# Kernel optimization log

Measured on AMD Instinct MI355X. Metric: run time of the kernel, lower is better.

The kernel has to match this reference:

```python
"""Hybrid diffusion-backbone block: parallel bidirectional retention (RetNet, chunkwise) and gated linear attention (GLA, chunked) branches merged by per-channel sigmoid gates, then a SwiGLU FFN. Both sub-layers use sandwich RMSNorm with adaLN modulation. Context tokens act as an un-noised prefix: their keys/values give the starting scan state of each direction.

Inputs:  x (BATCH, SEQ, D_MODEL) latent tokens; c (BATCH, D_MODEL) conditioning vector;
         ctx (BATCH, CTX_LEN, D_MODEL) context tokens; c_ctx (D_MODEL,) learned context modulation vector;
         per-layer weights stacked on a leading DEPTH axis.
Output:  (BATCH, SEQ, D_MODEL) updated latent stream.
"""
import jax, jax.numpy as jnp
from jax import lax
import numpy as np

D_MODEL = 2048
BATCH = 2
SEQ = 4096
DEPTH = 1

GRID_W = 64
CTX_LEN = 256
RET_HEADS = 4
RET_DK = 256
RET_DV = 256
GLA_HEADS = 4
GLA_DK = 128
GLA_DV = 256
GLA_LOW_RANK = 16
GLA_GATE_NORM = 16.0
CHUNK = 64
D_FF = ((8 * D_MODEL // 3 + 255) // 256) * 256
ROPE_BASE = 10000.0
EPS = 1e-6

RET_QK = RET_HEADS * RET_DK
RET_VW = RET_HEADS * RET_DV
GLA_KW = GLA_HEADS * GLA_DK
GLA_VW = GLA_HEADS * GLA_DV
SPLIT_SIZES = (RET_QK, RET_VW, GLA_KW, GLA_VW, 2 * GLA_LOW_RANK,
               RET_QK, RET_VW, GLA_KW, GLA_VW, D_MODEL, D_MODEL)
N_CTX_COLS = RET_QK + RET_VW + GLA_KW + GLA_VW + 2 * GLA_LOW_RANK
D_IN = sum(SPLIT_SIZES)


def rms_norm(t, w):
    tf = t.astype(jnp.float32)
    return tf * lax.rsqrt(jnp.mean(tf * tf, axis=-1, keepdims=True) + EPS) * w


def split_cols(p, sizes):
    offsets = []
    acc = 0
    for s in sizes[:-1]:
        acc += s
        offsets.append(acc)
    return jnp.split(p, offsets, axis=-1)


def to_heads(t, n_heads):
    b, l, _ = t.shape
    return t.reshape(b, l, n_heads, -1).transpose(0, 2, 1, 3).astype(jnp.float32)


def merge_heads(t):
    b, h, l, d = t.shape
    return t.transpose(0, 2, 1, 3).reshape(b, l, h * d)


def axial_rope_tables(pos_r, pos_c, dk):
    n_f = dk // 4
    inv = ROPE_BASE ** (-jnp.arange(n_f, dtype=jnp.float32) / n_f)
    ang = jnp.concatenate([pos_r[:, None] * inv, pos_c[:, None] * inv], axis=-1)
    return jnp.cos(ang), jnp.sin(ang)


def apply_rope(t, cos, sin):
    half = t.shape[-1] // 2
    t1, t2 = t[..., :half], t[..., half:]
    return jnp.concatenate([t1 * cos - t2 * sin, t1 * sin + t2 * cos], axis=-1)


def head_layer_norm(o):
    mu = jnp.mean(o, axis=-1, keepdims=True)
    var = jnp.mean(jnp.square(o - mu), axis=-1, keepdims=True)
    return (o - mu) * lax.rsqrt(var + EPS)


def head_rms_norm(o):
    return o * lax.rsqrt(jnp.mean(o * o, axis=-1, keepdims=True) + EPS)


def ctx_final_state(k, v, log_a):
    b = jnp.cumsum(log_a, axis=2)
    w = jnp.exp(b[:, :, -1:, :] - b)
    return jnp.einsum('bhjd,bhjv->bhdv', k * w, v)


def chunk_recurrence(q, k, v, log_a, s0, exclusive):
    '''Chunkwise form of S_t = a_t * S_{t-1} + k_t^T v_t, o_t = q_t S_t (inclusive)
    or o_t = q_t (a_t * S_{t-1}) (exclusive). log_a has last dim dk (per-key gate) or 1 (per-head scalar).'''
    bsz, nh, length, _ = q.shape
    dv = v.shape[-1]
    n_chunks = length // CHUNK
    scalar = log_a.shape[-1] == 1
    mask = jnp.tril(jnp.ones((CHUNK, CHUNK), dtype=bool), k=-1 if exclusive else 0)

    def chunks(t):
        return jnp.moveaxis(t.reshape(bsz, nh, n_chunks, CHUNK, t.shape[-1]), 2, 0)

    def step(s, inp):
        qc, kc, vc, ac = inp
        b = jnp.cumsum(ac, axis=2)
        b_last = b[:, :, -1:, :]
        diff = b[:, :, :, None, :] - b[:, :, None, :, :]
        decay = jnp.exp(jnp.where(mask[:, :, None], diff, -jnp.inf))
        if scalar:
            scores = jnp.einsum('bhid,bhjd->bhij', qc, kc) * decay[..., 0]
        else:
            scores = jnp.einsum('bhid,bhjd,bhijd->bhij', qc, kc, decay)
        o = (jnp.einsum('bhij,bhjv->bhiv', scores, vc)
             + jnp.einsum('bhid,bhdv->bhiv', qc * jnp.exp(b), s))
        s_new = (jnp.exp(b_last[:, :, 0, :, None]) * s
                 + jnp.einsum('bhjd,bhjv->bhdv', kc * jnp.exp(b_last - b), vc))
        return s_new, o

    _, o = lax.scan(step, s0, (chunks(q), chunks(k), chunks(v), chunks(log_a)))
    return jnp.moveaxis(o, 0, 2).reshape(bsz, nh, length, dv)


def bidirectional_recurrence(q, k, v, la_f, la_b, kc, vc, lac_f, lac_b):
    '''Forward (inclusive) + backward (exclusive) scans over latent tokens; each direction starts
    from its own direction's final context state. Sequence axis is 2.'''
    flip = lambda t: jnp.flip(t, axis=2)
    s_f = ctx_final_state(kc, vc, lac_f)
    s_b = ctx_final_state(flip(kc), flip(vc), flip(lac_b))
    o_f = chunk_recurrence(q, k, v, la_f, s_f, False)
    o_b = flip(chunk_recurrence(flip(q), flip(k), flip(v), flip(la_b), s_b, True))
    return o_f + o_b


def hybrid_mixer(h, hc, w_in, ret_decay, gla_a_up, gla_a_bias, ret_gn, gla_gn,
                 w_up_ret, w_up_gla, w_out, cos, sin):
    f32 = jnp.float32
    bsz, length, _ = h.shape
    lc = hc.shape[1]
    p = h @ w_in
    pc = hc @ w_in[:, :N_CTX_COLS]
    rk, rv, gk, gv, ga, rq, rg, gq, gg, gate_a, gate_b = split_cols(p, SPLIT_SIZES)
    rkc, rvc, gkc, gvc, gac = split_cols(pc, SPLIT_SIZES[:5])

    log_gamma = -jnp.exp(ret_decay.astype(f32))

    def ret_la(n, d):
        return jnp.broadcast_to(log_gamma[d][None, :, None, None], (bsz, RET_HEADS, n, 1))

    q_r = apply_rope(to_heads(rq, RET_HEADS), cos, sin) * (RET_DK ** -0.5)
    k_r = apply_rope(to_heads(rk, RET_HEADS), cos, sin)
    o_r = bidirectional_recurrence(q_r, k_r, to_heads(rv, RET_HEADS), ret_la(length, 0), ret_la(length, 1),
                                   to_heads(rkc, RET_HEADS), to_heads(rvc, RET_HEADS),
                                   ret_la(lc, 0), ret_la(lc, 1))
    o_r = merge_heads(head_layer_norm(o_r)) * ret_gn * jax.nn.silu(rg.astype(f32))
    y_ret = o_r @ w_up_ret

    def gla_la(a_low, d):
        z = a_low[..., d * GLA_LOW_RANK:(d + 1) * GLA_LOW_RANK] @ gla_a_up[d] + gla_a_bias[d]
        return to_heads(jax.nn.log_sigmoid(z.astype(f32)) / GLA_GATE_NORM, GLA_HEADS)

    q_g = to_heads(gq, GLA_HEADS) * (GLA_DK ** -0.5)
    o_g = bidirectional_recurrence(q_g, to_heads(gk, GLA_HEADS), to_heads(gv, GLA_HEADS),
                                   gla_la(ga, 0), gla_la(ga, 1),
                                   to_heads(gkc, GLA_HEADS), to_heads(gvc, GLA_HEADS),
                                   gla_la(gac, 0), gla_la(gac, 1))
    o_g = merge_heads(head_rms_norm(o_g)) * gla_gn * jax.nn.silu(gg.astype(f32))
    y_gla = o_g @ w_up_gla

    merged = jax.nn.sigmoid(gate_a.astype(f32)) * y_ret + jax.nn.sigmoid(gate_b.astype(f32)) * y_gla
    return merged @ w_out


def setup_inputs(seed: int = 0) -> dict:
    key = jax.random.key(seed)
    ks = jax.random.split(key, 24)
    f32 = jnp.float32

    def nrm(k, shape, scale):
        return jax.random.normal(k, shape, f32) * scale

    ret_init = np.log(-np.log(1.0 - np.exp(np.linspace(np.log(1.0 / 32), np.log(1.0 / 512), RET_HEADS))))
    ret_decay = jnp.asarray(ret_init, f32)[None, None, :] + nrm(ks[10], (DEPTH, 2, RET_HEADS), 0.05)
    return {
        'x': nrm(ks[0], (BATCH, SEQ, D_MODEL), 1.0),
        'c': nrm(ks[1], (BATCH, D_MODEL), 1.0),
        'ctx': nrm(ks[2], (BATCH, CTX_LEN, D_MODEL), 1.0),
        'c_ctx': nrm(ks[3], (D_MODEL,), 1.0),
        'w_mod': nrm(ks[4], (DEPTH, D_MODEL, 6 * D_MODEL), 0.5 * D_MODEL ** -0.5),
        'b_mod': nrm(ks[5], (DEPTH, 6 * D_MODEL), 0.01),
        'norm_mix_pre': 1.0 + nrm(ks[6], (DEPTH, D_MODEL), 0.05),
        'norm_mix_post': 1.0 + nrm(ks[7], (DEPTH, D_MODEL), 0.05),
        'norm_ffn_pre': 1.0 + nrm(ks[8], (DEPTH, D_MODEL), 0.05),
        'norm_ffn_post': 1.0 + nrm(ks[9], (DEPTH, D_MODEL), 0.05),
        'w_in': nrm(ks[11], (DEPTH, D_MODEL, D_IN), D_MODEL ** -0.5),
        'ret_decay': ret_decay,
        'gla_a_up': nrm(ks[12], (DEPTH, 2, GLA_LOW_RANK, GLA_KW), GLA_LOW_RANK ** -0.5),
        'gla_a_bias': nrm(ks[13], (DEPTH, 2, GLA_KW), 0.01),
        'ret_gn': 1.0 + nrm(ks[14], (DEPTH, RET_VW), 0.05),
        'gla_gn': 1.0 + nrm(ks[15], (DEPTH, GLA_VW), 0.05),
        'w_up_ret': nrm(ks[16], (DEPTH, RET_VW, D_MODEL), RET_VW ** -0.5),
        'w_up_gla': nrm(ks[17], (DEPTH, GLA_VW, D_MODEL), GLA_VW ** -0.5),
        'w_out': nrm(ks[18], (DEPTH, D_MODEL, D_MODEL), D_MODEL ** -0.5),
        'ffn_w_gate': nrm(ks[19], (DEPTH, D_MODEL, D_FF), D_MODEL ** -0.5),
        'ffn_w_up': nrm(ks[20], (DEPTH, D_MODEL, D_FF), D_MODEL ** -0.5),
        'ffn_w_down': nrm(ks[21], (DEPTH, D_FF, D_MODEL), D_FF ** -0.5),
    }


def reference(x, c, ctx, c_ctx, w_mod, b_mod, norm_mix_pre, norm_mix_post, norm_ffn_pre, norm_ffn_post,
              w_in, ret_decay, gla_a_up, gla_a_bias, ret_gn, gla_gn, w_up_ret, w_up_gla, w_out,
              ffn_w_gate, ffn_w_up, ffn_w_down):
    f32 = jnp.float32
    out_dtype = x.dtype
    length = x.shape[1]
    rows = length // GRID_W
    pos_r = jnp.repeat(jnp.arange(rows, dtype=f32), GRID_W)
    pos_c = jnp.tile(jnp.arange(GRID_W, dtype=f32), rows)
    cos, sin = axial_rope_tables(pos_r, pos_c, RET_DK)

    h_state = x.astype(f32)
    for i in range(DEPTH):
        mod = jax.nn.silu(c.astype(f32)) @ w_mod[i] + b_mod[i]
        sh1, sc1, g1, sh2, sc2, g2 = jnp.split(mod, 6, axis=-1)
        mod_c = jax.nn.silu(c_ctx.astype(f32)) @ w_mod[i][:, :2 * D_MODEL] + b_mod[i][:2 * D_MODEL]
        shc, scc = jnp.split(mod_c, 2)

        h = rms_norm(h_state, norm_mix_pre[i]) * (1.0 + sc1[:, None]) + sh1[:, None]
        hc = rms_norm(ctx, norm_mix_pre[i]) * (1.0 + scc) + shc
        y = hybrid_mixer(h, hc, w_in[i], ret_decay[i], gla_a_up[i], gla_a_bias[i], ret_gn[i], gla_gn[i],
                         w_up_ret[i], w_up_gla[i], w_out[i], cos, sin)
        h_state = h_state + g1[:, None] * rms_norm(y, norm_mix_post[i])

        h = rms_norm(h_state, norm_ffn_pre[i]) * (1.0 + sc2[:, None]) + sh2[:, None]
        y = (jax.nn.silu(h @ ffn_w_gate[i]) * (h @ ffn_w_up[i])) @ ffn_w_down[i]
        h_state = h_state + g2[:, None] * rms_norm(y, norm_ffn_post[i])
    return h_state.astype(out_dtype)
```

## Files before the change

### kernel.hip

```cpp
#include <hip/hip_runtime.h>
#include <hip/hip_cooperative_groups.h>
#include <cstdio>
#include <cstring>
namespace cg = cooperative_groups;

namespace pg8 {
#define PG8_LAS __attribute__((address_space(3)))
typedef unsigned short bf16_t;
typedef short bf16x8 __attribute__((ext_vector_type(8)));
typedef float f32x4 __attribute__((ext_vector_type(4)));
typedef unsigned u32x4 __attribute__((ext_vector_type(4)));
constexpr int BM = 256, BK = 64, HALF = 128, HTB = HALF * BK * 2  , STAGE_BYTES = 8 * HTB, NXCD = 8, WGM = 8;

__host__ __device__ __forceinline__ int lds_byte(int r, int c) { const int st = (r >> 4) * 2 + (c >> 5), rr = r & 15, cc = c & 31, ob = rr * 64 + cc * 2; return st * 1024 + (ob ^ (((ob >> 9) & 1) << 5)); }
__host__ __device__ __forceinline__ void stage_rc(int b, int& R, int& C) { const int st = b / 1024, sb = b % 1024, swz = sb ^ (((sb >> 9) & 1) << 5); R = (st >> 1) * 16 + swz / 64; C = (st & 1) * 32 + (swz % 64) / 2; }
__host__ __device__ __forceinline__ int perm32(int rho) { const int n = rho >> 4, i = rho & 15; return 8 * (i >> 2) + 4 * n + (i & 3); }

struct Unit { int pm, pn; };
struct Gemm { const bf16_t* A; const bf16_t* Bt; int M, N, K; };

struct StaticOrder {
    int nM, nN, nwg, G, c;
    __host__ __device__ void init(int M, int N, int G_, int c_) { nM = M / BM; nN = N / BM; nwg = nM * nN; G = G_; c = c_; }
    __host__ __device__ bool next(int i, Unit& u) const {
        const long L = (long)i * G + c; if (L >= nwg) return false;
        int wgid = (int)L; { const int q = nwg / NXCD, r = nwg % NXCD, xcd = wgid % NXCD, off = wgid / NXCD; wgid = (xcd < r ? xcd * (q + 1) : r * (q + 1) + (xcd - r) * q) + off; }
        const int nig = WGM * nN, gid = wgid / nig, fm = gid * WGM, gsz = (nM - fm) < WGM ? (nM - fm) : WGM;
        u.pm = fm + ((wgid % nig) % gsz); u.pn = (wgid % nig) / gsz; return true;
    }
    __device__ __forceinline__ void a_ready(const Unit&) const {}
    __device__ __forceinline__ void done(const Unit&) const {}
};


template <class Epi, class Sched>
__device__ __forceinline__ void gemm_phase(PG8_LAS unsigned char* lds, const Gemm g, const Sched& S, const Epi& E) {
    const int tid = threadIdx.x, wid = __builtin_amdgcn_readfirstlane(tid >> 6), lane = tid & 63, wr = wid >> 2, wc = wid & 3, fr = lane & 15, fq = lane >> 4;
    const int K = g.K, nt = K / BK;
    unsigned voffA[2], voffB[2];
#pragma unroll
    for (int i = 0; i < 2; ++i) { int R, C; stage_rc(tid * 16 + i * 8192, R, C); const int Rb = Epi::PERM ? ((R & ~31) + perm32(R & 31)) : R;
        voffA[i] = (unsigned)(R * K + C) * 2u; voffB[i] = (unsigned)(Rb * K + C) * 2u; }
    const size_t kstep = (size_t)(BK * 2);
    const size_t hstep = (size_t)HALF * K * 2;
    const size_t tstep = 2 * hstep;
    const unsigned ldsw = (unsigned)wid * 1024u;
    const int aoff = lds_byte(wr * 64 + fr, fq * 8), boff = lds_byte(wc * 32 + fr, fq * 8);
#define PG8_SA(b, h) (((b) * 2 + (h)) * HTB)
#define PG8_SB(b, h) ((4 + (b) * 2 + (h)) * HTB)
#define PG8_STAGE(bufoff, gbase, voff) do { _Pragma("unroll") for (int _i = 0; _i < 2; ++_i) \
        __builtin_amdgcn_global_load_lds((const unsigned*)((const char*)(gbase) + (voff)[_i]), (PG8_LAS unsigned*)(lds + (bufoff) + ldsw + _i * 8192), 16, 0, 0); } while (0)
#define PG8_LDA(dst, b, h) do { _Pragma("unroll") for (int m = 0; m < 4; ++m) _Pragma("unroll") for (int k = 0; k < 2; ++k) dst[m][k] = *(const PG8_LAS bf16x8*)(lds + PG8_SA(b, h) + aoff + m * 2048 + k * 1024); } while (0)
#define PG8_LDB(dst, b, h) do { _Pragma("unroll") for (int n = 0; n < 2; ++n) _Pragma("unroll") for (int k = 0; k < 2; ++k) dst[n][k] = *(const PG8_LAS bf16x8*)(lds + PG8_SB(b, h) + boff + n * 2048 + k * 1024); } while (0)
#define PG8_MMA(ai, bj, At, Bt) do { __builtin_amdgcn_s_setprio(1); _Pragma("unroll") for (int m = 0; m < 4; ++m) _Pragma("unroll") for (int n = 0; n < 2; ++n) _Pragma("unroll") for (int k = 0; k < 2; ++k) \
        acc[ai][bj][m][n] = __builtin_amdgcn_mfma_f32_16x16x32_bf16(Bt[n][k], At[m][k], acc[ai][bj][m][n], 0, 0, 0); __builtin_amdgcn_s_setprio(0); } while (0)
#define PG8_WAIT_V(n) asm volatile("s_waitcnt vmcnt(" #n ")" ::: "memory")
#define PG8_WAIT_L(n) asm volatile("s_waitcnt lgkmcnt(" #n ")" ::: "memory")
#define PG8_BAR __builtin_amdgcn_s_barrier()
#define PG8_SCHED __builtin_amdgcn_sched_barrier(0)
    Unit cur, nxt; int ui = 0;
    if (!S.next(0, cur)) return;
    f32x4 acc[2][2][4][2];
#pragma unroll
    for (int a = 0; a < 2; ++a)
#pragma unroll
        for (int b = 0; b < 2; ++b)
#pragma unroll
            for (int m = 0; m < 4; ++m)
#pragma unroll
                for (int n = 0; n < 2; ++n) acc[a][b][m][n] = (f32x4){0.f, 0.f, 0.f, 0.f};
    bf16x8 At[4][2], B0[2][2], B1[2][2];
    const char* cA = (const char*)g.A + (size_t)cur.pm * tstep; const char* cB = (const char*)g.Bt + (size_t)cur.pn * tstep;
    S.a_ready(cur);
    PG8_STAGE(PG8_SB(0, 0), cB, voffB); PG8_STAGE(PG8_SA(0, 0), cA, voffA); PG8_STAGE(PG8_SB(0, 1), cB + hstep, voffB); PG8_STAGE(PG8_SA(0, 1), cA + hstep, voffA);
    if (wr == 1) PG8_BAR;
    PG8_WAIT_V(4); PG8_BAR;
    PG8_STAGE(PG8_SB(1, 0), cB + kstep, voffB); PG8_STAGE(PG8_SA(1, 0), cA + kstep, voffA); PG8_STAGE(PG8_SB(1, 1), cB + hstep + kstep, voffB);
    PG8_WAIT_V(6); PG8_BAR;
    for (;;) {
        const bool has_next = S.next(ui + 1, nxt);
        const char* nA = has_next ? (const char*)g.A + (size_t)nxt.pm * tstep : cA; const char* nB = has_next ? (const char*)g.Bt + (size_t)nxt.pn * tstep : cB;
        for (int t = 0; t < nt; t += 2) {
            const bool last = (t == nt - 2);
            const char* a1 = cA + (size_t)(t + 1) * kstep;
            const char* a2 = last ? nA : cA + (size_t)(t + 2) * kstep; const char* b2 = last ? nB : cB + (size_t)(t + 2) * kstep;
            const char* a3 = a2 + kstep; const char* b3 = b2 + kstep;
            if (last && has_next) S.a_ready(nxt);
            PG8_LDB(B0, 0, 0); PG8_SCHED; PG8_LDA(At, 0, 0); PG8_STAGE(PG8_SA(1, 1), a1 + hstep, voffA);
            PG8_WAIT_L(8); PG8_BAR; PG8_WAIT_L(0); PG8_MMA(0, 0, At, B0); PG8_BAR; PG8_SCHED;
            PG8_LDB(B1, 0, 1); PG8_STAGE(PG8_SB(0, 0), b2, voffB);
            PG8_BAR; PG8_WAIT_L(0); PG8_MMA(0, 1, At, B1); PG8_BAR;
            PG8_LDA(At, 0, 1); PG8_STAGE(PG8_SA(0, 0), a2, voffA);
            PG8_BAR; PG8_WAIT_L(0); PG8_MMA(1, 0, At, B0); PG8_BAR; PG8_SCHED;
            PG8_STAGE(PG8_SB(0, 1), b2 + hstep, voffB);
            PG8_WAIT_V(6); PG8_BAR; PG8_MMA(1, 1, At, B1); PG8_BAR;
            PG8_LDB(B0, 1, 0); PG8_SCHED; PG8_LDA(At, 1, 0); PG8_STAGE(PG8_SA(0, 1), a2 + hstep, voffA);
            PG8_WAIT_L(8); PG8_BAR; PG8_WAIT_L(0); PG8_MMA(0, 0, At, B0); PG8_BAR; PG8_SCHED;
            PG8_LDB(B1, 1, 1); PG8_STAGE(PG8_SB(1, 0), b3, voffB);
            PG8_BAR; PG8_WAIT_L(0); PG8_MMA(0, 1, At, B1); PG8_BAR;
            PG8_LDA(At, 1, 1); PG8_STAGE(PG8_SA(1, 0), a3, voffA);
            PG8_BAR; PG8_WAIT_L(0); PG8_MMA(1, 0, At, B0); PG8_BAR; PG8_SCHED;
            PG8_STAGE(PG8_SB(1, 1), b3 + hstep, voffB);
            PG8_WAIT_V(6); PG8_BAR; PG8_MMA(1, 1, At, B1); PG8_BAR;
        }
        if constexpr (!Epi::AFTER_DRAIN) { E(acc, cur, wr, wc, fr, fq); S.done(cur); }
        if (!has_next) break;
#pragma unroll
        for (int a = 0; a < 2; ++a)
#pragma unroll
            for (int b = 0; b < 2; ++b)
#pragma unroll
                for (int m = 0; m < 4; ++m)
#pragma unroll
                    for (int n = 0; n < 2; ++n) acc[a][b][m][n] = (f32x4){0.f, 0.f, 0.f, 0.f};
        cur = nxt; cA = nA; cB = nB; ++ui;
    }
    PG8_WAIT_V(0);
    if (wr == 0) PG8_BAR;
    PG8_BAR;
    if constexpr (Epi::AFTER_DRAIN) { E.fused(acc, cur, wr, wc, fr, fq, lds, wid, lane); S.done(cur); }
#undef PG8_SA
#undef PG8_SB
#undef PG8_STAGE
#undef PG8_LDA
#undef PG8_LDB
#undef PG8_MMA
#undef PG8_WAIT_V
#undef PG8_WAIT_L
#undef PG8_BAR
#undef PG8_SCHED
}
}

using pg8::bf16_t; using pg8::bf16x8; using pg8::f32x4; using pg8::u32x4;
#define LAS __attribute__((address_space(3)))
typedef short s16x4 __attribute__((ext_vector_type(4)));
typedef unsigned u32x2 __attribute__((ext_vector_type(2)));

constexpr int D = 2048, NB = 2, SEQ = 4096, NTOK = NB * SEQ, LC = 256, NCTX = NB * LC, MROWS = NTOK + NCTX;
constexpr int DIN = 11296, LDP = 11520, DFF = 5632, NGU = 2 * DFF;
constexpr int C_RK = 0, C_RV = 1024, C_GK = 2048, C_GV = 2560, C_GA = 3584, C_RQ = 3840, C_RG = 4864, C_GQ = 5888, C_GG = 6400, C_GTA = 7424, C_GTB = 9472;
constexpr float EPS = 1e-6f;
constexpr int NTHREADS = 512, LDS_BYTES = 147456;

constexpr size_t WS_W1T = 0;
constexpr size_t WS_HALL = WS_W1T + (size_t)LDP * D * 2;
constexpr size_t WS_OF = WS_W1T, WS_OB = WS_OF + (size_t)NTOK * D * 2, WS_MERGED = WS_W1T;
constexpr size_t WS_WUR = WS_HALL + (size_t)MROWS * D * 2;
constexpr size_t WS_WUG = WS_WUR + (size_t)D * 1024 * 2;
constexpr size_t WS_WOUT = WS_WUG + (size_t)D * 1024 * 2;
constexpr size_t WS_WGU = WS_WOUT + (size_t)D * D * 2;
constexpr size_t WS_WD = WS_WGU + (size_t)NGU * D * 2;
constexpr size_t WS_PALL = WS_WD + (size_t)D * DFF * 2;
constexpr size_t WS_Y = WS_PALL, WS_H2 = WS_Y + (size_t)NTOK * D * 4, WS_ACT = WS_H2 + (size_t)NTOK * D * 2;
constexpr size_t WS_GA = WS_PALL + (size_t)MROWS * LDP * 2;
constexpr size_t WS_MOD = WS_GA + (size_t)MROWS * 32 * 4;
constexpr size_t WS_ROPE = WS_MOD + (size_t)3 * 12288 * 4;
constexpr size_t WS_END = WS_ROPE + 2 * 64 * 64 * 4;
static_assert(WS_OB + (size_t)NTOK * D * 2 <= WS_WUR, "o_f/o_b must fit in the dead W1T+HALL region");
static_assert(WS_ACT + (size_t)NTOK * DFF * 2 <= WS_GA, "y/h2/act must fit in the dead PALL region");

struct Params {
    const float *x, *c, *ctx, *c_ctx, *w_mod, *b_mod, *n_mix_pre, *n_mix_post, *n_ffn_pre, *n_ffn_post, *w_in, *ret_decay, *gla_a_up, *gla_a_bias,
        *ret_gn, *gla_gn, *w_up_ret, *w_up_gla, *w_out, *ffn_g, *ffn_u, *ffn_d;
    float* out; unsigned char* ws; int ph_lo, ph_hi;
};

__device__ __forceinline__ float bf_lo(unsigned u) { return __uint_as_float(u << 16); }
__device__ __forceinline__ float bf_hi(unsigned u) { return __uint_as_float(u & 0xffff0000u); }
typedef __bf16 bf16v2_t __attribute__((ext_vector_type(2)));
typedef float f32v2_t __attribute__((ext_vector_type(2)));
__device__ __forceinline__ unsigned pk2(float lo, float hi) { const f32v2_t f = {lo, hi}; const bf16v2_t b = __builtin_convertvector(f, bf16v2_t); return __builtin_bit_cast(unsigned, b); }
__device__ __forceinline__ float wave_sum(float v) {
#pragma unroll
    for (int o = 1; o < 64; o <<= 1) v += __shfl_xor(v, o);
    return v;
}
__device__ __forceinline__ float sigmoidf_(float v) { return 1.0f / (1.0f + __expf(-v)); }
__device__ __forceinline__ float siluf_(float v) { return v / (1.0f + __expf(-v)); }
#define LDS_WAIT() asm volatile("s_waitcnt lgkmcnt(0)" ::: "memory")

__device__ __forceinline__ void tr_item(const float* __restrict__ W, int K, int N, bf16_t* __restrict__ WT, int drow, LAS float* scr, int k0, int n0, int lane) {
#pragma unroll 8
    for (int i = 0; i < 32; ++i) { const int kk = 2 * i + (lane >> 5); scr[kk * 33 + (lane & 31)] = W[(size_t)(k0 + kk) * N + n0 + (lane & 31)]; }
    LDS_WAIT(); __builtin_amdgcn_wave_barrier();
    const int c = lane & 7;
#pragma unroll
    for (int j = 0; j < 4; ++j) { const int n = (lane >> 3) + 8 * j; const LAS float* s = scr + (8 * c) * 33 + n;
        u32x4 o; o.x = pk2(s[0 * 33], s[1 * 33]); o.y = pk2(s[2 * 33], s[3 * 33]); o.z = pk2(s[4 * 33], s[5 * 33]); o.w = pk2(s[6 * 33], s[7 * 33]);
        *(u32x4*)(WT + (size_t)(drow + n) * K + k0 + 8 * c) = o; }
    LDS_WAIT(); __builtin_amdgcn_wave_barrier();
}

__device__ __forceinline__ void phase0(const Params& P, LAS unsigned char* lds) {
    const int tid = threadIdx.x, lane = tid & 63, wave = tid >> 6, G = gridDim.x;
    unsigned char* ws = P.ws;
    for (int item = blockIdx.x; item < 96; item += G) {
        LAS float* sv = (LAS float*)lds;
        LAS float* red = (LAS float*)(lds + 24576);
        for (int i = tid; i < 3 * 2048; i += NTHREADS) { const int r = i >> 11, k = i & 2047; const float v = r < 2 ? P.c[r * 2048 + k] : P.c_ctx[k]; sv[i] = siluf_(v); }
        __syncthreads();
        const int cq = tid & 31, kg = tid >> 5, n0 = item * 128 + cq * 4;
        f32x4 a0 = {0.f, 0.f, 0.f, 0.f}, a1 = a0, a2 = a0;
#pragma unroll 4
        for (int k = kg; k < 2048; k += 16) { const f32x4 w = *(const f32x4*)(P.w_mod + (size_t)k * 12288 + n0); a0 += sv[k] * w; a1 += sv[2048 + k] * w; a2 += sv[4096 + k] * w; }
#pragma unroll
        for (int j = 0; j < 4; ++j) { red[(kg * 3 + 0) * 128 + cq * 4 + j] = a0[j]; red[(kg * 3 + 1) * 128 + cq * 4 + j] = a1[j]; red[(kg * 3 + 2) * 128 + cq * 4 + j] = a2[j]; }
        __syncthreads();
        if (tid < 384) { const int r = tid >> 7, n = tid & 127; float s = 0.f;
#pragma unroll
            for (int g = 0; g < 16; ++g) s += red[(g * 3 + r) * 128 + n];
            ((float*)(ws + WS_MOD))[r * 12288 + item * 128 + n] = s + P.b_mod[item * 128 + n]; }
        __syncthreads();
    }
    if (blockIdx.x == G - 1) {
        float* rope = (float*)(ws + WS_ROPE);
        for (int e = tid; e < 4096; e += NTHREADS) { const int pos = e >> 6, i = e & 63;
            const float inv = powf(10000.0f, -(float)i / 64.0f); const float ang = (float)pos * inv;
            double rev = (double)ang * 0.15915494309189535; rev -= floor(rev); const float fr = (float)rev;
            rope[e] = __builtin_amdgcn_cosf(fr); rope[4096 + e] = __builtin_amdgcn_sinf(fr); }
    }
    { u32x4* z = (u32x4*)(ws + WS_W1T + (size_t)3616 * D * 2); const u32x4 zero = {0u, 0u, 0u, 0u};
      for (int i = blockIdx.x * NTHREADS + tid; i < 224 * D * 2 / 16; i += G * NTHREADS) z[i] = zero; }
    LAS float* scr = (LAS float*)(lds + wave * 8448);
    constexpr int I1 = 32 * (DIN / 32), IU = 16 * 64, IO = 32 * 64, IG = 32 * (DFF / 32), IDN = (DFF / 64) * 64;
    constexpr int NIT = I1 + 2 * IU + IO + 2 * IG + IDN;
    for (int it = blockIdx.x * 8 + wave; it < NIT; it += G * 8) {
        int r = it;
        if (r < I1) { const int nbk = DIN / 32, kb = r / nbk, nb = r % nbk, n0 = nb * 32; tr_item(P.w_in, D, DIN, (bf16_t*)(ws + WS_W1T), n0 < 3616 ? n0 : n0 + 224, scr, kb * 64, n0, lane); continue; } r -= I1;
        if (r < IU) { const int kb = r / 64, nb = r % 64; tr_item(P.w_up_ret, 1024, D, (bf16_t*)(ws + WS_WUR), nb * 32, scr, kb * 64, nb * 32, lane); continue; } r -= IU;
        if (r < IU) { const int kb = r / 64, nb = r % 64; tr_item(P.w_up_gla, 1024, D, (bf16_t*)(ws + WS_WUG), nb * 32, scr, kb * 64, nb * 32, lane); continue; } r -= IU;
        if (r < IO) { const int kb = r / 64, nb = r % 64; tr_item(P.w_out, D, D, (bf16_t*)(ws + WS_WOUT), nb * 32, scr, kb * 64, nb * 32, lane); continue; } r -= IO;
        if (r < IG) { const int nbk = DFF / 32, kb = r / nbk, nb = r % nbk, n0 = nb * 32; tr_item(P.ffn_g, D, DFF, (bf16_t*)(ws + WS_WGU), (n0 >> 7) * 256 + (n0 & 127), scr, kb * 64, n0, lane); continue; } r -= IG;
        if (r < IG) { const int nbk = DFF / 32, kb = r / nbk, nb = r % nbk, n0 = nb * 32; tr_item(P.ffn_u, D, DFF, (bf16_t*)(ws + WS_WGU), (n0 >> 7) * 256 + 128 + (n0 & 127), scr, kb * 64, n0, lane); continue; } r -= IG;
        { const int kb = r / 64, nb = r % 64; tr_item(P.ffn_d, DFF, D, (bf16_t*)(ws + WS_WD), nb * 32, scr, kb * 64, nb * 32, lane); }
    }
}

__device__ __forceinline__ void phase1(const Params& P) {
    const int tid = threadIdx.x, lane = tid & 63, wave = tid >> 6, G = gridDim.x;
    const float* mod = (const float*)(P.ws + WS_MOD);
    bf16_t* hall = (bf16_t*)(P.ws + WS_HALL);
    for (int row = blockIdx.x * 8 + wave; row < MROWS; row += G * 8) {
        const float* src = row < NTOK ? P.x + (size_t)row * D : P.ctx + (size_t)(row - NTOK) * D;
        const int mr = row < NTOK ? row / SEQ : 2;
        const float* sh = mod + (size_t)mr * 12288; const float* sc = sh + 2048;
        f32x4 v[8]; float ss = 0.f;
#pragma unroll
        for (int j = 0; j < 8; ++j) { v[j] = ((const f32x4*)src)[64 * j + lane]; ss += (v[j].x * v[j].x + v[j].y * v[j].y) + (v[j].z * v[j].z + v[j].w * v[j].w); }
        const float rinv = 1.0f / sqrtf(wave_sum(ss) * (1.0f / D) + EPS);
#pragma unroll
        for (int j = 0; j < 8; ++j) { const int c4 = 64 * j + lane; const f32x4 w = ((const f32x4*)P.n_mix_pre)[c4], s = ((const f32x4*)sc)[c4], h = ((const f32x4*)sh)[c4];
            const f32x4 o = v[j] * rinv * w * (s + 1.0f) + h;
            u32x2 pk; pk.x = pk2(o.x, o.y); pk.y = pk2(o.z, o.w); ((u32x2*)(hall + (size_t)row * D))[c4] = pk; }
    }
}

struct EpiP {
    static constexpr bool PERM = true, AFTER_DRAIN = false;
    bf16_t* O; float* ga;
    __device__ __forceinline__ void operator()(const f32x4 (&acc)[2][2][4][2], const pg8::Unit& u, int wr, int wc, int fr, int fq) const {
        const int row0 = u.pm * 256 + wr * 64 + fr, col0 = u.pn * 256 + wc * 32 + 8 * fq;
#pragma unroll
        for (int ai = 0; ai < 2; ++ai)
#pragma unroll
            for (int m = 0; m < 4; ++m) { bf16_t* rowp = O + (size_t)(row0 + ai * 128 + m * 16) * LDP + col0;
#pragma unroll
                for (int bj = 0; bj < 2; ++bj) { const f32x4 v0 = acc[ai][bj][m][0], v1 = acc[ai][bj][m][1];
                    u32x4 w; w.x = pk2(v0[0], v0[1]); w.y = pk2(v0[2], v0[3]); w.z = pk2(v1[0], v1[1]); w.w = pk2(v1[2], v1[3]);
                    *(u32x4*)(rowp + bj * 128) = w; } }
        if (u.pn == 14 && wc == 0) {
#pragma unroll
            for (int ai = 0; ai < 2; ++ai)
#pragma unroll
                for (int m = 0; m < 4; ++m) { float* g = ga + (size_t)(row0 + ai * 128 + m * 16) * 32 + 8 * fq;
                    *(f32x4*)g = acc[ai][0][m][0]; *(f32x4*)(g + 4) = acc[ai][0][m][1]; }
        }
    }
};
template <int SECOND> struct EpiGate {
    static constexpr bool PERM = true, AFTER_DRAIN = false;
    bf16_t* O; const bf16_t* pall;
    __device__ __forceinline__ void operator()(const f32x4 (&acc)[2][2][4][2], const pg8::Unit& u, int wr, int wc, int fr, int fq) const {
        const int row0 = u.pm * 256 + wr * 64 + fr, col0 = u.pn * 256 + wc * 32 + 8 * fq;
#pragma unroll
        for (int ai = 0; ai < 2; ++ai)
#pragma unroll
            for (int m = 0; m < 4; ++m) { const int row = row0 + ai * 128 + m * 16; bf16_t* rowp = O + (size_t)row * D + col0;
                const bf16_t* gp = pall + (size_t)row * LDP + (SECOND ? C_GTB : C_GTA) + col0;
#pragma unroll
                for (int bj = 0; bj < 2; ++bj) { const f32x4 v0 = acc[ai][bj][m][0], v1 = acc[ai][bj][m][1];
                    const u32x4 g = *(const u32x4*)(gp + bj * 128);
                    float r[8];
                    r[0] = sigmoidf_(bf_lo(g.x)) * v0[0]; r[1] = sigmoidf_(bf_hi(g.x)) * v0[1]; r[2] = sigmoidf_(bf_lo(g.y)) * v0[2]; r[3] = sigmoidf_(bf_hi(g.y)) * v0[3];
                    r[4] = sigmoidf_(bf_lo(g.z)) * v1[0]; r[5] = sigmoidf_(bf_hi(g.z)) * v1[1]; r[6] = sigmoidf_(bf_lo(g.w)) * v1[2]; r[7] = sigmoidf_(bf_hi(g.w)) * v1[3];
                    if (SECOND) { const u32x4 p = *(const u32x4*)(rowp + bj * 128);
                        r[0] += bf_lo(p.x); r[1] += bf_hi(p.x); r[2] += bf_lo(p.y); r[3] += bf_hi(p.y); r[4] += bf_lo(p.z); r[5] += bf_hi(p.z); r[6] += bf_lo(p.w); r[7] += bf_hi(p.w); }
                    u32x4 w; w.x = pk2(r[0], r[1]); w.y = pk2(r[2], r[3]); w.z = pk2(r[4], r[5]); w.w = pk2(r[6], r[7]);
                    *(u32x4*)(rowp + bj * 128) = w; } }
    }
};
struct EpiF32 {
    static constexpr bool PERM = false, AFTER_DRAIN = false;
    float* C; int ldc;
    __device__ __forceinline__ void operator()(const f32x4 (&acc)[2][2][4][2], const pg8::Unit& u, int wr, int wc, int fr, int fq) const {
        const int row0 = u.pm * 256 + wr * 64 + fr, col0 = u.pn * 256 + wc * 32 + 4 * fq;
#pragma unroll
        for (int ai = 0; ai < 2; ++ai)
#pragma unroll
            for (int m = 0; m < 4; ++m) { float* rowp = C + (size_t)(row0 + ai * 128 + m * 16) * ldc + col0;
#pragma unroll
                for (int bj = 0; bj < 2; ++bj)
#pragma unroll
                    for (int n = 0; n < 2; ++n) *(f32x4*)(rowp + bj * 128 + n * 16) = acc[ai][bj][m][n]; }
    }
};
struct EpiSwiGLU {
    static constexpr bool PERM = true, AFTER_DRAIN = false;
    bf16_t* O;
    __device__ __forceinline__ void operator()(const f32x4 (&acc)[2][2][4][2], const pg8::Unit& u, int wr, int wc, int fr, int fq) const {
        const int row0 = u.pm * 256 + wr * 64 + fr, col0 = u.pn * 128 + wc * 32 + 8 * fq;
#pragma unroll
        for (int ai = 0; ai < 2; ++ai)
#pragma unroll
            for (int m = 0; m < 4; ++m) { bf16_t* rowp = O + (size_t)(row0 + ai * 128 + m * 16) * DFF + col0;
                const f32x4 g0 = acc[ai][0][m][0], g1 = acc[ai][0][m][1], u0 = acc[ai][1][m][0], u1 = acc[ai][1][m][1];
                u32x4 w; w.x = pk2(siluf_(g0[0]) * u0[0], siluf_(g0[1]) * u0[1]); w.y = pk2(siluf_(g0[2]) * u0[2], siluf_(g0[3]) * u0[3]);
                w.z = pk2(siluf_(g1[0]) * u1[0], siluf_(g1[1]) * u1[1]); w.w = pk2(siluf_(g1[2]) * u1[2], siluf_(g1[3]) * u1[3]);
                *(u32x4*)rowp = w; }
    }
};

__device__ __forceinline__ bf16x8 tr_frag(LAS unsigned char* X, int pitchB, int k0, int c0, int lane) {
    const int i = lane & 15, Q = lane >> 4;
    const int off = (k0 + Q * 8 + (i >> 2)) * pitchB + (c0 + 4 * (i & 3)) * 2;
    const s16x4 lo = __builtin_amdgcn_ds_read_tr16_b64_v4i16((LAS s16x4*)(X + off));
    const s16x4 hi = __builtin_amdgcn_ds_read_tr16_b64_v4i16((LAS s16x4*)(X + off + 4 * pitchB));
    bf16x8 r; r[0] = lo[0]; r[1] = lo[1]; r[2] = lo[2]; r[3] = lo[3]; r[4] = hi[0]; r[5] = hi[1]; r[6] = hi[2]; r[7] = hi[3]; return r;
}
#define MFMA16(a, b, c) __builtin_amdgcn_mfma_f32_16x16x32_bf16(a, b, c, 0, 0, 0)

template <int DK, bool RET>
__device__ __forceinline__ void chain_run(const Params& P, int chain, LAS unsigned char* lds) {
    constexpr int PQ = (DK + 8) * 2, PV = 80, PP = 144;
    constexpr int O_QD = 0, O_KD = O_QD + 64 * PQ, O_VV = O_KD + 64 * PQ, O_PP = O_VV + 64 * PV, O_ST = O_PP + 64 * PP, O_EL = O_ST + 32 * PQ, O_X = O_EL + DK * 4;
    constexpr int MT = DK / 128;
    const int tid = threadIdx.x, lane = tid & 63, wave = tid >> 6, l15 = lane & 15, quad = lane >> 4;
    const int s = chain & 7, dir = (chain >> 3) & 1, h = (chain >> 4) & 3, b = chain >> 6;
    const bf16_t* pall = (const bf16_t*)(P.ws + WS_PALL);
    const int kcol = RET ? C_RK + h * 256 : C_GK + h * 128, qcol = RET ? C_RQ + h * 256 : C_GQ + h * 128, vcol = (RET ? C_RV : C_GV) + h * 256 + s * 32;
    bf16_t* obase = (bf16_t*)(P.ws + (dir ? WS_OB : WS_OF)) + (RET ? 0 : 1024) + h * 256 + s * 32;
    LAS unsigned char* QD = lds + O_QD; LAS unsigned char* KD = lds + O_KD; LAS unsigned char* VV = lds + O_VV; LAS unsigned char* PPb = lds + O_PP; LAS unsigned char* ST = lds + O_ST;
    LAS float* EL = (LAS float*)(lds + O_EL);
    for (int i = tid; i < 32 * PQ / 4; i += NTHREADS) ((LAS unsigned*)ST)[i] = 0u;
    float lg = 0.f;
    float aup0[16], aup1[16], bias0 = 0.f, bias1 = 0.f;
    LAS float* ROPE = (LAS float*)(lds + O_X);
    LAS float* GAc = (LAS float*)(lds + O_X);
    LAS float* TOT = (LAS float*)(lds + O_X + 4096);
    const int dp = tid & 63, tg = tid >> 6;
    if (RET) {
        lg = -__expf(P.ret_decay[dir * 4 + h]);
        const float* rope = (const float*)(P.ws + WS_ROPE);
        for (int i = tid; i < 8192; i += NTHREADS) ROPE[i] = rope[i];
        if (tid < DK) EL[tid] = __expf(64.0f * lg);
    } else {
#pragma unroll
        for (int r = 0; r < 16; ++r) { aup0[r] = P.gla_a_up[(size_t)(dir * 16 + r) * 512 + h * 128 + 2 * dp]; aup1[r] = P.gla_a_up[(size_t)(dir * 16 + r) * 512 + h * 128 + 2 * dp + 1]; }
        bias0 = P.gla_a_bias[dir * 512 + h * 128 + 2 * dp]; bias1 = P.gla_a_bias[dir * 512 + h * 128 + 2 * dp + 1];
    }
    f32x4 sacc[MT][2];
#pragma unroll
    for (int a = 0; a < MT; ++a) { sacc[a][0] = (f32x4){0.f, 0.f, 0.f, 0.f}; sacc[a][1] = (f32x4){0.f, 0.f, 0.f, 0.f}; }
    __syncthreads();

    for (int step = 0; step < 68; ++step) {
        const bool isctx = step < 4;
        const int cidx = isctx ? (dir ? 3 - step : step) : (dir ? 63 - (step - 4) : step - 4);
        const int rowbase = isctx ? NTOK + b * LC + cidx * 64 : b * SEQ + cidx * 64;
        if (RET) {
#pragma unroll
            for (int u = 0; u < 2; ++u) {
                const int item = tid + NTHREADS * u, t = item >> 4, d0 = (item & 15) * 8;
                const bf16_t* rp = pall + (size_t)(rowbase + t) * LDP;
                const float bt = (dir ? (float)(64 - t) : (float)(t + 1)) * lg;
                const float sk = __expf(-bt), sq = 0.0625f * __expf(bt);
                const u32x4 ka = *(const u32x4*)(rp + kcol + d0), kb = *(const u32x4*)(rp + kcol + 128 + d0);
                if (isctx) {
                    u32x4 o1, o2;
                    o1.x = pk2(bf_lo(ka.x) * sk, bf_hi(ka.x) * sk); o1.y = pk2(bf_lo(ka.y) * sk, bf_hi(ka.y) * sk); o1.z = pk2(bf_lo(ka.z) * sk, bf_hi(ka.z) * sk); o1.w = pk2(bf_lo(ka.w) * sk, bf_hi(ka.w) * sk);
                    o2.x = pk2(bf_lo(kb.x) * sk, bf_hi(kb.x) * sk); o2.y = pk2(bf_lo(kb.y) * sk, bf_hi(kb.y) * sk); o2.z = pk2(bf_lo(kb.z) * sk, bf_hi(kb.z) * sk); o2.w = pk2(bf_lo(kb.w) * sk, bf_hi(kb.w) * sk);
                    *(LAS u32x4*)(KD + t * PQ + d0 * 2) = o1; *(LAS u32x4*)(KD + t * PQ + (128 + d0) * 2) = o2;
                } else {
                    const u32x4 qa = *(const u32x4*)(rp + qcol + d0), qb = *(const u32x4*)(rp + qcol + 128 + d0);
                    const int pos = d0 < 64 ? cidx : t, i0 = d0 & 63;
                    const f32x4 c0 = *(LAS f32x4*)(ROPE + pos * 64 + i0), c1 = *(LAS f32x4*)(ROPE + pos * 64 + i0 + 4);
                    const f32x4 s0 = *(LAS f32x4*)(ROPE + 4096 + pos * 64 + i0), s1 = *(LAS f32x4*)(ROPE + 4096 + pos * 64 + i0 + 4);
                    const float cs[8] = {c0.x, c0.y, c0.z, c0.w, c1.x, c1.y, c1.z, c1.w}, sn[8] = {s0.x, s0.y, s0.z, s0.w, s1.x, s1.y, s1.z, s1.w};
                    const unsigned kaw[4] = {ka.x, ka.y, ka.z, ka.w}, kbw[4] = {kb.x, kb.y, kb.z, kb.w}, qaw[4] = {qa.x, qa.y, qa.z, qa.w}, qbw[4] = {qb.x, qb.y, qb.z, qb.w};
                    unsigned k1[4], k2[4], q1[4], q2[4];
#pragma unroll
                    for (int e = 0; e < 4; ++e) {
                        const float ca = cs[2 * e], cb = cs[2 * e + 1], sa = sn[2 * e], sb = sn[2 * e + 1];
                        float t1a = bf_lo(kaw[e]), t1b = bf_hi(kaw[e]), t2a = bf_lo(kbw[e]), t2b = bf_hi(kbw[e]);
                        k1[e] = pk2((t1a * ca - t2a * sa) * sk, (t1b * cb - t2b * sb) * sk); k2[e] = pk2((t1a * sa + t2a * ca) * sk, (t1b * sb + t2b * cb) * sk);
                        t1a = bf_lo(qaw[e]); t1b = bf_hi(qaw[e]); t2a = bf_lo(qbw[e]); t2b = bf_hi(qbw[e]);
                        q1[e] = pk2((t1a * ca - t2a * sa) * sq, (t1b * cb - t2b * sb) * sq); q2[e] = pk2((t1a * sa + t2a * ca) * sq, (t1b * sb + t2b * cb) * sq);
                    }
                    *(LAS u32x4*)(KD + t * PQ + d0 * 2) = (u32x4){k1[0], k1[1], k1[2], k1[3]}; *(LAS u32x4*)(KD + t * PQ + (128 + d0) * 2) = (u32x4){k2[0], k2[1], k2[2], k2[3]};
                    *(LAS u32x4*)(QD + t * PQ + d0 * 2) = (u32x4){q1[0], q1[1], q1[2], q1[3]}; *(LAS u32x4*)(QD + t * PQ + (128 + d0) * 2) = (u32x4){q2[0], q2[1], q2[2], q2[3]};
                }
            }
            if (tid < 256) { const int t = tid >> 2, part = tid & 3; *(LAS u32x4*)(VV + t * PV + part * 16) = *(const u32x4*)(pall + (size_t)(rowbase + t) * LDP + vcol + part * 8); }
        } else {
            unsigned qv[8], kv[8];
#pragma unroll
            for (int j = 0; j < 8; ++j) { const bf16_t* rp = pall + (size_t)(rowbase + tg * 8 + j) * LDP; kv[j] = *(const unsigned*)(rp + kcol + 2 * dp); qv[j] = isctx ? 0u : *(const unsigned*)(rp + qcol + 2 * dp); }
            if (tid < 256) { const int t = tid >> 2, part = tid & 3; *(LAS u32x4*)(VV + t * PV + part * 16) = *(const u32x4*)(pall + (size_t)(rowbase + t) * LDP + vcol + part * 8);
                *(LAS f32x4*)(GAc + t * 16 + part * 4) = *(const f32x4*)((const float*)(P.ws + WS_GA) + (size_t)(rowbase + t) * 32 + dir * 16 + part * 4); }
            __syncthreads();
            float b0[8], b1[8];
#pragma unroll
            for (int j = 0; j < 8; ++j) { const LAS float* g = GAc + (tg * 8 + j) * 16; float z0 = bias0, z1 = bias1;
#pragma unroll
                for (int r = 0; r < 16; ++r) { const float gv = g[r]; z0 += gv * aup0[r]; z1 += gv * aup1[r]; }
                b0[j] = (fminf(z0, 0.f) - __logf(1.0f + __expf(-fabsf(z0)))) * 0.0625f; b1[j] = (fminf(z1, 0.f) - __logf(1.0f + __expf(-fabsf(z1)))) * 0.0625f; }
            float r0 = 0.f, r1 = 0.f;
            if (dir == 0) {
#pragma unroll
                for (int j = 0; j < 8; ++j) { r0 += b0[j]; b0[j] = r0; r1 += b1[j]; b1[j] = r1; }
            } else {
#pragma unroll
                for (int j = 7; j >= 0; --j) { r0 += b0[j]; b0[j] = r0; r1 += b1[j]; b1[j] = r1; }
            }
            TOT[tg * 128 + 2 * dp] = r0; TOT[tg * 128 + 2 * dp + 1] = r1;
            __syncthreads();
            float off0 = 0.f, off1 = 0.f, tot0 = 0.f, tot1 = 0.f;
#pragma unroll
            for (int g = 0; g < 8; ++g) { const float a0 = TOT[g * 128 + 2 * dp], a1 = TOT[g * 128 + 2 * dp + 1]; tot0 += a0; tot1 += a1;
                const bool inc = dir == 0 ? (g < tg) : (g > tg); off0 += inc ? a0 : 0.f; off1 += inc ? a1 : 0.f; }
#pragma unroll
            for (int j = 0; j < 8; ++j) { const int t = tg * 8 + j; const float e0 = b0[j] + off0, e1 = b1[j] + off1;
                *(LAS unsigned*)(KD + t * PQ + 4 * dp) = pk2(bf_lo(kv[j]) * __expf(-e0), bf_hi(kv[j]) * __expf(-e1));
                if (!isctx) *(LAS unsigned*)(QD + t * PQ + 4 * dp) = pk2(bf_lo(qv[j]) * (0.08838834764831845f * __expf(e0)), bf_hi(qv[j]) * (0.08838834764831845f * __expf(e1))); }
            if (tg == 0) { EL[2 * dp] = __expf(tot0); EL[2 * dp + 1] = __expf(tot1); }
        }
        __syncthreads();
        f32x4 oacc = {0.f, 0.f, 0.f, 0.f};
        const int ti = wave >> 1, tn = wave & 1;
        if (!isctx) {
            const int tj0 = (wave & 1) * 2;
            f32x4 p0 = {0.f, 0.f, 0.f, 0.f}, p1 = p0;
#pragma unroll
            for (int k0 = 0; k0 < DK; k0 += 32) {
                const bf16x8 a = *(LAS bf16x8*)(QD + (ti * 16 + l15) * PQ + (k0 + quad * 8) * 2);
                const bf16x8 k0f = *(LAS bf16x8*)(KD + (tj0 * 16 + l15) * PQ + (k0 + quad * 8) * 2);
                const bf16x8 k1f = *(LAS bf16x8*)(KD + ((tj0 + 1) * 16 + l15) * PQ + (k0 + quad * 8) * 2);
                const bf16x8 sf = *(LAS bf16x8*)(ST + (tn * 16 + l15) * PQ + (k0 + quad * 8) * 2);
                p0 = MFMA16(a, k0f, p0); p1 = MFMA16(a, k1f, p1); oacc = MFMA16(a, sf, oacc);
            }
#pragma unroll
            for (int r = 0; r < 4; ++r) { const int i = ti * 16 + quad * 4 + r, j0 = tj0 * 16 + l15, j1 = j0 + 16;
                const bool m0 = dir ? (j0 > i) : (j0 <= i), m1 = dir ? (j1 > i) : (j1 <= i);
                const unsigned w0 = pk2(m0 ? p0[r] : 0.f, 0.f), w1 = pk2(m1 ? p1[r] : 0.f, 0.f);
                *(LAS unsigned short*)(PPb + i * PP + j0 * 2) = (unsigned short)w0; *(LAS unsigned short*)(PPb + i * PP + j1 * 2) = (unsigned short)w1; }
        }
        __syncthreads();
        const bf16x8 vf0a = tr_frag(VV, PV, 0, 0, lane), vf0b = tr_frag(VV, PV, 32, 0, lane), vf1a = tr_frag(VV, PV, 0, 16, lane), vf1b = tr_frag(VV, PV, 32, 16, lane);
        if (!isctx) {
            const bf16x8 pa = *(LAS bf16x8*)(PPb + (ti * 16 + l15) * PP + (quad * 8) * 2), pb = *(LAS bf16x8*)(PPb + (ti * 16 + l15) * PP + (32 + quad * 8) * 2);
            oacc = MFMA16(pa, tn ? vf1a : vf0a, oacc); oacc = MFMA16(pb, tn ? vf1b : vf0b, oacc);
#pragma unroll
            for (int r = 0; r < 4; ++r) { const int i = ti * 16 + quad * 4 + r; obase[(size_t)(rowbase + i) * D + tn * 16 + l15] = (bf16_t)(pk2(oacc[r], 0.f) & 0xffffu); }
        }
#pragma unroll
        for (int a = 0; a < MT; ++a) { const int mt = wave * MT + a;
            const bf16x8 ka = tr_frag(KD, PQ, 0, mt * 16, lane), kb = tr_frag(KD, PQ, 32, mt * 16, lane);
            sacc[a][0] = MFMA16(ka, vf0a, sacc[a][0]); sacc[a][0] = MFMA16(kb, vf0b, sacc[a][0]);
            sacc[a][1] = MFMA16(ka, vf1a, sacc[a][1]); sacc[a][1] = MFMA16(kb, vf1b, sacc[a][1]);
            const f32x4 el = *(LAS f32x4*)(EL + mt * 16 + quad * 4);
            sacc[a][0] *= el; sacc[a][1] *= el;
            u32x2 w0, w1; w0.x = pk2(sacc[a][0][0], sacc[a][0][1]); w0.y = pk2(sacc[a][0][2], sacc[a][0][3]); w1.x = pk2(sacc[a][1][0], sacc[a][1][1]); w1.y = pk2(sacc[a][1][2], sacc[a][1][3]);
            *(LAS u32x2*)(ST + (l15) * PQ + (mt * 16 + quad * 4) * 2) = w0; *(LAS u32x2*)(ST + (16 + l15) * PQ + (mt * 16 + quad * 4) * 2) = w1; }
        __syncthreads();
    }
}

__device__ __forceinline__ void phase3(const Params& P, LAS unsigned char* lds) {
    for (int blk = blockIdx.x; blk < 256; blk += gridDim.x) {
        const int x = blk & 7, y = blk >> 3, grp = x * 4 + (y >> 3), s = y & 7, idx = grp >> 1;
        const int chain = (idx << 3) | s;
        if (grp & 1) chain_run<128, false>(P, chain, lds); else chain_run<256, true>(P, chain, lds);
        __syncthreads();
    }
}

__device__ __forceinline__ void phase4(const Params& P) {
    const int tid = threadIdx.x, lane = tid & 63, wave = tid >> 6, G = gridDim.x;
    const bf16_t* of = (const bf16_t*)(P.ws + WS_OF); const bf16_t* ob = (const bf16_t*)(P.ws + WS_OB); const bf16_t* pall = (const bf16_t*)(P.ws + WS_PALL);
    bf16_t* onr = (bf16_t*)P.out; bf16_t* ong = onr + (size_t)NTOK * 1024;
    for (int T = blockIdx.x * 8 + wave; T < NTOK; T += G * 8) {
#pragma unroll
        for (int hh = 0; hh < 8; ++hh) {
            const int col = hh * 256 + lane * 4;
            const u32x2 a = *(const u32x2*)(of + (size_t)T * D + col), bb = *(const u32x2*)(ob + (size_t)T * D + col);
            float v[4] = {bf_lo(a.x) + bf_lo(bb.x), bf_hi(a.x) + bf_hi(bb.x), bf_lo(a.y) + bf_lo(bb.y), bf_hi(a.y) + bf_hi(bb.y)};
            const bool ret = hh < 4; const int hc = (hh & 3) * 256 + lane * 4;
            const u32x2 gt = *(const u32x2*)(pall + (size_t)T * LDP + (ret ? C_RG : C_GG) + hc);
            const f32x4 gn = *(const f32x4*)((ret ? P.ret_gn : P.gla_gn) + hc);
            float rs;
            if (ret) { const float mean = wave_sum((v[0] + v[1]) + (v[2] + v[3])) * (1.0f / 256.0f);
#pragma unroll
                for (int e = 0; e < 4; ++e) v[e] -= mean; }
            rs = 1.0f / sqrtf(wave_sum((v[0] * v[0] + v[1] * v[1]) + (v[2] * v[2] + v[3] * v[3])) * (1.0f / 256.0f) + EPS);
            u32x2 o; o.x = pk2(v[0] * rs * gn.x * siluf_(bf_lo(gt.x)), v[1] * rs * gn.y * siluf_(bf_hi(gt.x))); o.y = pk2(v[2] * rs * gn.z * siluf_(bf_lo(gt.y)), v[3] * rs * gn.w * siluf_(bf_hi(gt.y)));
            *(u32x2*)((ret ? onr : ong) + (size_t)T * 1024 + hc) = o;
        }
    }
}

__device__ __forceinline__ void phase7(const Params& P) {
    const int tid = threadIdx.x, lane = tid & 63, wave = tid >> 6, G = gridDim.x;
    const float* mod = (const float*)(P.ws + WS_MOD); const float* Y = (const float*)(P.ws + WS_Y); bf16_t* h2 = (bf16_t*)(P.ws + WS_H2);
    for (int row = blockIdx.x * 8 + wave; row < NTOK; row += G * 8) {
        const float* mb = mod + (size_t)(row / SEQ) * 12288;
        f32x4 v[8]; float ss = 0.f;
#pragma unroll
        for (int j = 0; j < 8; ++j) { v[j] = ((const f32x4*)(Y + (size_t)row * D))[64 * j + lane]; ss += (v[j].x * v[j].x + v[j].y * v[j].y) + (v[j].z * v[j].z + v[j].w * v[j].w); }
        const float rinv = 1.0f / sqrtf(wave_sum(ss) * (1.0f / D) + EPS);
        float ss2 = 0.f;
#pragma unroll
        for (int j = 0; j < 8; ++j) { const int c4 = 64 * j + lane; const f32x4 xv = ((const f32x4*)(P.x + (size_t)row * D))[c4], w = ((const f32x4*)P.n_mix_post)[c4], g1 = ((const f32x4*)(mb + 4096))[c4];
            v[j] = xv + g1 * (v[j] * rinv * w); ((f32x4*)(P.out + (size_t)row * D))[c4] = v[j];
            ss2 += (v[j].x * v[j].x + v[j].y * v[j].y) + (v[j].z * v[j].z + v[j].w * v[j].w); }
        const float rinv2 = 1.0f / sqrtf(wave_sum(ss2) * (1.0f / D) + EPS);
#pragma unroll
        for (int j = 0; j < 8; ++j) { const int c4 = 64 * j + lane; const f32x4 w = ((const f32x4*)P.n_ffn_pre)[c4], sh = ((const f32x4*)(mb + 6144))[c4], sc = ((const f32x4*)(mb + 8192))[c4];
            const f32x4 o = v[j] * rinv2 * w * (sc + 1.0f) + sh;
            u32x2 pk; pk.x = pk2(o.x, o.y); pk.y = pk2(o.z, o.w); ((u32x2*)(h2 + (size_t)row * D))[c4] = pk; }
    }
}
__device__ __forceinline__ void phase10(const Params& P) {
    const int tid = threadIdx.x, lane = tid & 63, wave = tid >> 6, G = gridDim.x;
    const float* mod = (const float*)(P.ws + WS_MOD); const float* Y = (const float*)(P.ws + WS_Y);
    for (int row = blockIdx.x * 8 + wave; row < NTOK; row += G * 8) {
        const float* mb = mod + (size_t)(row / SEQ) * 12288;
        f32x4 v[8]; float ss = 0.f;
#pragma unroll
        for (int j = 0; j < 8; ++j) { v[j] = ((const f32x4*)(Y + (size_t)row * D))[64 * j + lane]; ss += (v[j].x * v[j].x + v[j].y * v[j].y) + (v[j].z * v[j].z + v[j].w * v[j].w); }
        const float rinv = 1.0f / sqrtf(wave_sum(ss) * (1.0f / D) + EPS);
#pragma unroll
        for (int j = 0; j < 8; ++j) { const int c4 = 64 * j + lane; f32x4* op = (f32x4*)(P.out + (size_t)row * D) + c4; const f32x4 hs = *op, w = ((const f32x4*)P.n_ffn_post)[c4], g2 = ((const f32x4*)(mb + 10240))[c4];
            *op = hs + g2 * (v[j] * rinv * w); }
    }
}

__global__ __launch_bounds__(512, 2) void hybrid_block_fwd(Params P) {
    extern __shared__ __attribute__((aligned(16))) unsigned char shm[];
    LAS unsigned char* lds = (LAS unsigned char*)shm;
    cg::grid_group grid = cg::this_grid();
    unsigned char* ws = P.ws;
    const int G = gridDim.x, c = blockIdx.x;
#define PHASE(n, ...) if (P.ph_lo <= (n) && (n) < P.ph_hi) { __VA_ARGS__; if ((n) + 1 < P.ph_hi) { asm volatile("s_waitcnt vmcnt(0)" ::: "memory"); grid.sync(); } }
    PHASE(0, phase0(P, lds))
    PHASE(1, phase1(P))
    PHASE(2, { pg8::Gemm g{(const bf16_t*)(ws + WS_HALL), (const bf16_t*)(ws + WS_W1T), MROWS, LDP, D}; pg8::StaticOrder S; S.init(MROWS, LDP, G, c);
               EpiP E{(bf16_t*)(ws + WS_PALL), (float*)(ws + WS_GA)}; pg8::gemm_phase(lds, g, S, E); })
    PHASE(3, phase3(P, lds))
    PHASE(4, phase4(P))
    PHASE(5, { pg8::StaticOrder S; S.init(NTOK, D, G, c);
               { pg8::Gemm g{(const bf16_t*)P.out, (const bf16_t*)(ws + WS_WUR), NTOK, D, 1024}; EpiGate<0> E{(bf16_t*)(ws + WS_MERGED), (const bf16_t*)(ws + WS_PALL)}; pg8::gemm_phase(lds, g, S, E); }
               { pg8::Gemm g{(const bf16_t*)P.out + (size_t)NTOK * 1024, (const bf16_t*)(ws + WS_WUG), NTOK, D, 1024}; EpiGate<1> E{(bf16_t*)(ws + WS_MERGED), (const bf16_t*)(ws + WS_PALL)}; pg8::gemm_phase(lds, g, S, E); } })
    PHASE(6, { pg8::Gemm g{(const bf16_t*)(ws + WS_MERGED), (const bf16_t*)(ws + WS_WOUT), NTOK, D, D}; pg8::StaticOrder S; S.init(NTOK, D, G, c);
               EpiF32 E{(float*)(ws + WS_Y), D}; pg8::gemm_phase(lds, g, S, E); })
    PHASE(7, phase7(P))
    PHASE(8, { pg8::Gemm g{(const bf16_t*)(ws + WS_H2), (const bf16_t*)(ws + WS_WGU), NTOK, NGU, D}; pg8::StaticOrder S; S.init(NTOK, NGU, G, c);
               EpiSwiGLU E{(bf16_t*)(ws + WS_ACT)}; pg8::gemm_phase(lds, g, S, E); })
    PHASE(9, { pg8::Gemm g{(const bf16_t*)(ws + WS_ACT), (const bf16_t*)(ws + WS_WD), NTOK, D, DFF}; pg8::StaticOrder S; S.init(NTOK, D, G, c);
               EpiF32 E{(float*)(ws + WS_Y), D}; pg8::gemm_phase(lds, g, S, E); })
    PHASE(10, phase10(P))
#undef PHASE
}

#ifndef N_LAUNCH_MODE
#define N_LAUNCH_MODE 1
#endif
extern "C" void kernel_launch(void* const* d_in, const int* in_sizes, int n_in, void* d_out, int out_size, void* d_ws, size_t ws_size, hipStream_t stream) {
    static int grid = 0;
    if (grid == 0) {
        if (n_in != 22 || out_size != NTOK * D || ws_size < WS_END) { fprintf(stderr, "kernel_launch: unexpected sizes (n_in %d out %d ws %zu need %zu)\n", n_in, out_size, ws_size, (size_t)WS_END); grid = -1; return; }
        int dev = 0, cus = 0, per_cu = 0;
        hipGetDevice(&dev); hipDeviceGetAttribute(&cus, hipDeviceAttributeMultiprocessorCount, dev);
        if (hipFuncSetAttribute((const void*)hybrid_block_fwd, hipFuncAttributeMaxDynamicSharedMemorySize, LDS_BYTES) != hipSuccess) { fprintf(stderr, "kernel_launch: hipFuncSetAttribute failed\n"); grid = -1; return; }
        if (hipOccupancyMaxActiveBlocksPerMultiprocessor(&per_cu, (const void*)hybrid_block_fwd, NTHREADS, LDS_BYTES) != hipSuccess || per_cu < 1) { fprintf(stderr, "kernel_launch: occupancy query says %d\n", per_cu); (void)hipGetLastError(); per_cu = 1; }
        grid = cus * 1;
        fprintf(stderr, "kernel_launch: grid %d (cus %d, per_cu %d)\n", grid, cus, per_cu);
    }
    if (grid < 0) return;
    Params p; memset(&p, 0, sizeof(p));
    const float** pp = (const float**)&p;
    for (int i = 0; i < 22; ++i) pp[i] = (const float*)d_in[i];
    p.out = (float*)d_out; p.ws = (unsigned char*)d_ws;
#if N_LAUNCH_MODE == 1
    p.ph_lo = 0; p.ph_hi = 11;
    { void* args[] = {&p}; hipError_t e = hipLaunchCooperativeKernel((void*)hybrid_block_fwd, dim3(grid), dim3(NTHREADS), args, LDS_BYTES, stream);
      if (e != hipSuccess) fprintf(stderr, "cooperative launch failed: %s (grid %d)\n", hipGetErrorString(e), grid); }
#else
    for (int ph = 0; ph < 11; ++ph) { p.ph_lo = ph; p.ph_hi = ph + 1; void* args[] = {&p};
        hipError_t e = hipLaunchCooperativeKernel((void*)hybrid_block_fwd, dim3(grid), dim3(NTHREADS), args, LDS_BYTES, stream);
        if (e != hipSuccess) fprintf(stderr, "cooperative launch %d failed: %s (grid %d)\n", ph, hipGetErrorString(e), grid); }
#endif
}
```

Baseline: 1.874 ms.

## Precompute GLA decay and RoPE in a new phase; prefetch chunks in scan loop

Adds a grid-wide phase that computes GLA log-decay gating, pre-scales GLA k/q into new workspace buffers with per-chunk totals, and applies RoPE and q scaling in place to retention q/k. The chunk scan then copies preloaded tiles from registers and software-prefetches the next chunk's global loads during compute. Retention decay moves from per-token k/q scaling to precomputed decay masks, output rescaling and a decay-scaled V copy. The per-chunk gate math and its extra barriers leave the serial scan, at the cost of one more grid sync, extra workspace traffic and more LDS.

```diff
diff --git a/kernel.hip b/kernel.hip
--- a/kernel.hip
+++ b/kernel.hip
@@ -156,7 +156,12 @@
 constexpr size_t WS_GA = WS_PALL + (size_t)MROWS * LDP * 2;
 constexpr size_t WS_MOD = WS_GA + (size_t)MROWS * 32 * 4;
 constexpr size_t WS_ROPE = WS_MOD + (size_t)3 * 12288 * 4;
-constexpr size_t WS_END = WS_ROPE + 2 * 64 * 64 * 4;
+constexpr size_t WS_GKF = WS_ROPE + 2 * 64 * 64 * 4;
+constexpr size_t WS_GKB = WS_GKF + (size_t)MROWS * 512 * 2;
+constexpr size_t WS_GQF = WS_GKB + (size_t)MROWS * 512 * 2;
+constexpr size_t WS_GQB = WS_GQF + (size_t)NTOK * 512 * 2;
+constexpr size_t WS_GEL = WS_GQB + (size_t)NTOK * 512 * 2;
+constexpr size_t WS_END = WS_GEL + (size_t)136 * 2 * 512 * 4;
 static_assert(WS_OB + (size_t)NTOK * D * 2 <= WS_WUR, "o_f/o_b must fit in the dead W1T+HALL region");
 static_assert(WS_ACT + (size_t)NTOK * DFF * 2 <= WS_GA, "y/h2/act must fit in the dead PALL region");
 
@@ -331,6 +336,73 @@
     }
 };
 
+__device__ __forceinline__ void phase25(const Params& P, LAS unsigned char* lds) {
+    const int tid = threadIdx.x, lane = tid & 63, wave = tid >> 6, G = gridDim.x;
+    bf16_t* pall = (bf16_t*)(P.ws + WS_PALL);
+    {
+        LAS float* GAc = (LAS float*)lds;
+        LAS float* TOT = (LAS float*)(lds + 8192);
+        const int dp = tid & 63, tg = tid >> 6;
+        const float* gaw = (const float*)(P.ws + WS_GA);
+        for (int item = blockIdx.x; item < 136 * 4; item += G) {
+            const int cb = item >> 2, h = item & 3, rowbase = cb * 64; const bool isctx = cb >= 128;
+            if (tid < 512) { const int t = tid >> 3, part = tid & 7; *(LAS f32x4*)(GAc + t * 32 + part * 4) = *(const f32x4*)(gaw + (size_t)(rowbase + t) * 32 + part * 4); }
+            unsigned kv[8], qv[8];
+#pragma unroll
+            for (int j = 0; j < 8; ++j) { const bf16_t* rp = pall + (size_t)(rowbase + tg * 8 + j) * LDP; kv[j] = *(const unsigned*)(rp + C_GK + h * 128 + 2 * dp); qv[j] = isctx ? 0u : *(const unsigned*)(rp + C_GQ + h * 128 + 2 * dp); }
+            __syncthreads();
+#pragma unroll 1
+            for (int dir = 0; dir < 2; ++dir) {
+                float aup0[16], aup1[16];
+#pragma unroll
+                for (int r = 0; r < 16; ++r) { aup0[r] = P.gla_a_up[(size_t)(dir * 16 + r) * 512 + h * 128 + 2 * dp]; aup1[r] = P.gla_a_up[(size_t)(dir * 16 + r) * 512 + h * 128 + 2 * dp + 1]; }
+                const float bias0 = P.gla_a_bias[dir * 512 + h * 128 + 2 * dp], bias1 = P.gla_a_bias[dir * 512 + h * 128 + 2 * dp + 1];
+                float b0[8], b1[8];
+#pragma unroll
+                for (int j = 0; j < 8; ++j) { const LAS float* g = GAc + (tg * 8 + j) * 32 + dir * 16; float z0 = bias0, z1 = bias1;
+#pragma unroll
+                    for (int r = 0; r < 16; ++r) { const float gv = g[r]; z0 += gv * aup0[r]; z1 += gv * aup1[r]; }
+                    b0[j] = (fminf(z0, 0.f) - __logf(1.0f + __expf(-fabsf(z0)))) * 0.0625f; b1[j] = (fminf(z1, 0.f) - __logf(1.0f + __expf(-fabsf(z1)))) * 0.0625f; }
+                float r0 = 0.f, r1 = 0.f;
+                if (dir == 0) {
+#pragma unroll
+                    for (int j = 0; j < 8; ++j) { r0 += b0[j]; b0[j] = r0; r1 += b1[j]; b1[j] = r1; }
+                } else {
+#pragma unroll
+                    for (int j = 7; j >= 0; --j) { r0 += b0[j]; b0[j] = r0; r1 += b1[j]; b1[j] = r1; }
+                }
+                TOT[tg * 128 + 2 * dp] = r0; TOT[tg * 128 + 2 * dp + 1] = r1;
+                __syncthreads();
+                float off0 = 0.f, off1 = 0.f, tot0 = 0.f, tot1 = 0.f;
+#pragma unroll
+                for (int g = 0; g < 8; ++g) { const float a0 = TOT[g * 128 + 2 * dp], a1 = TOT[g * 128 + 2 * dp + 1]; tot0 += a0; tot1 += a1;
+                    const bool inc = dir == 0 ? (g < tg) : (g > tg); off0 += inc ? a0 : 0.f; off1 += inc ? a1 : 0.f; }
+                bf16_t* gk = (bf16_t*)(P.ws + (dir ? WS_GKB : WS_GKF)); bf16_t* gq = (bf16_t*)(P.ws + (dir ? WS_GQB : WS_GQF));
+#pragma unroll
+                for (int j = 0; j < 8; ++j) { const int row = rowbase + tg * 8 + j; const float e0 = b0[j] + off0, e1 = b1[j] + off1;
+                    *(unsigned*)(gk + (size_t)row * 512 + h * 128 + 2 * dp) = pk2(bf_lo(kv[j]) * __expf(-e0), bf_hi(kv[j]) * __expf(-e1));
+                    if (!isctx) *(unsigned*)(gq + (size_t)row * 512 + h * 128 + 2 * dp) = pk2(bf_lo(qv[j]) * (0.08838834764831845f * __expf(e0)), bf_hi(qv[j]) * (0.08838834764831845f * __expf(e1))); }
+                if (tg == 0) { float* el = (float*)(P.ws + WS_GEL) + (size_t)(cb * 2 + dir) * 512 + h * 128; el[2 * dp] = __expf(tot0); el[2 * dp + 1] = __expf(tot1); }
+                __syncthreads();
+            }
+        }
+    }
+    {
+        const float* rope = (const float*)(P.ws + WS_ROPE);
+        for (int row = blockIdx.x * 8 + wave; row < NTOK; row += G * 8) {
+            const int t = row & (SEQ - 1), pos = lane < 32 ? (t >> 6) : (t & 63), i0 = (2 * lane) & 63;
+            const float c0 = rope[pos * 64 + i0], c1 = rope[pos * 64 + i0 + 1], s0 = rope[4096 + pos * 64 + i0], s1 = rope[4096 + pos * 64 + i0 + 1];
+            bf16_t* rp = pall + (size_t)row * LDP;
+#pragma unroll
+            for (int it = 0; it < 8; ++it) { const int col = (it < 4 ? C_RK : C_RQ) + (it & 3) * 256 + 2 * lane; const float sc = it < 4 ? 1.0f : 0.0625f;
+                const unsigned a = *(const unsigned*)(rp + col), bb = *(const unsigned*)(rp + col + 128);
+                const float t1a = bf_lo(a), t1b = bf_hi(a), t2a = bf_lo(bb), t2b = bf_hi(bb);
+                *(unsigned*)(rp + col) = pk2((t1a * c0 - t2a * s0) * sc, (t1b * c1 - t2b * s1) * sc);
+                *(unsigned*)(rp + col + 128) = pk2((t1a * s0 + t2a * c0) * sc, (t1b * s1 + t2b * c1) * sc); }
+        }
+    }
+}
+
 __device__ __forceinline__ bf16x8 tr_frag(LAS unsigned char* X, int pitchB, int k0, int c0, int lane) {
     const int i = lane & 15, Q = lane >> 4;
     const int off = (k0 + Q * 8 + (i >> 2)) * pitchB + (c0 + 4 * (i & 3)) * 2;
@@ -343,113 +415,70 @@
 template <int DK, bool RET>
 __device__ __forceinline__ void chain_run(const Params& P, int chain, LAS unsigned char* lds) {
     constexpr int PQ = (DK + 8) * 2, PV = 80, PP = 144;
-    constexpr int O_QD = 0, O_KD = O_QD + 64 * PQ, O_VV = O_KD + 64 * PQ, O_PP = O_VV + 64 * PV, O_ST = O_PP + 64 * PP, O_EL = O_ST + 32 * PQ, O_X = O_EL + DK * 4;
+    constexpr int O_QD = 0, O_KD = O_QD + 64 * PQ, O_VV = O_KD + 64 * PQ, O_VS = O_VV + 64 * PV, O_PP = O_VS + 64 * PV, O_ST = O_PP + 64 * PP, O_EL = O_ST + 32 * PQ;
     constexpr int MT = DK / 128;
+    constexpr int NPC = DK / 64, RPC = DK / 8;
     const int tid = threadIdx.x, lane = tid & 63, wave = tid >> 6, l15 = lane & 15, quad = lane >> 4;
     const int s = chain & 7, dir = (chain >> 3) & 1, h = (chain >> 4) & 3, b = chain >> 6;
     const bf16_t* pall = (const bf16_t*)(P.ws + WS_PALL);
-    const int kcol = RET ? C_RK + h * 256 : C_GK + h * 128, qcol = RET ? C_RQ + h * 256 : C_GQ + h * 128, vcol = (RET ? C_RV : C_GV) + h * 256 + s * 32;
+    const bf16_t* qsrc = RET ? pall + C_RQ + h * 256 : (const bf16_t*)(P.ws + (dir ? WS_GQB : WS_GQF)) + h * 128;
+    const bf16_t* ksrc = RET ? pall + C_RK + h * 256 : (const bf16_t*)(P.ws + (dir ? WS_GKB : WS_GKF)) + h * 128;
+    constexpr int QLD = RET ? LDP : 512;
+    const int vcol = (RET ? C_RV : C_GV) + h * 256 + s * 32;
     bf16_t* obase = (bf16_t*)(P.ws + (dir ? WS_OB : WS_OF)) + (RET ? 0 : 1024) + h * 256 + s * 32;
-    LAS unsigned char* QD = lds + O_QD; LAS unsigned char* KD = lds + O_KD; LAS unsigned char* VV = lds + O_VV; LAS unsigned char* PPb = lds + O_PP; LAS unsigned char* ST = lds + O_ST;
-    LAS float* EL = (LAS float*)(lds + O_EL);
+    LAS unsigned char* QD = lds + O_QD; LAS unsigned char* KD = lds + O_KD; LAS unsigned char* VV = lds + O_VV; LAS unsigned char* VS = lds + (RET ? O_VS : O_VV);
+    LAS unsigned char* PPb = lds + O_PP; LAS unsigned char* ST = lds + O_ST; LAS float* EL = (LAS float*)(lds + O_EL);
+#pragma nounroll
     for (int i = tid; i < 32 * PQ / 4; i += NTHREADS) ((LAS unsigned*)ST)[i] = 0u;
-    float lg = 0.f;
-    float aup0[16], aup1[16], bias0 = 0.f, bias1 = 0.f;
-    LAS float* ROPE = (LAS float*)(lds + O_X);
-    LAS float* GAc = (LAS float*)(lds + O_X);
-    LAS float* TOT = (LAS float*)(lds + O_X + 4096);
-    const int dp = tid & 63, tg = tid >> 6;
+    const int ti = wave >> 1, tn = wave & 1, tj0 = (wave & 1) * 2;
+    float dm0[4], dm1[4], rsc[4], vw = 1.f, elast = 1.f;
     if (RET) {
-        lg = -__expf(P.ret_decay[dir * 4 + h]);
-        const float* rope = (const float*)(P.ws + WS_ROPE);
-        for (int i = tid; i < 8192; i += NTHREADS) ROPE[i] = rope[i];
-        if (tid < DK) EL[tid] = __expf(64.0f * lg);
+        const float lg = -__expf(P.ret_decay[dir * 4 + h]);
+#pragma unroll
+        for (int r = 0; r < 4; ++r) { const int i = ti * 16 + quad * 4 + r, j0 = tj0 * 16 + l15, j1 = j0 + 16;
+            dm0[r] = dir ? (j0 > i ? __expf((float)(j0 - i) * lg) : 0.f) : (j0 <= i ? __expf((float)(i - j0) * lg) : 0.f);
+            dm1[r] = dir ? (j1 > i ? __expf((float)(j1 - i) * lg) : 0.f) : (j1 <= i ? __expf((float)(i - j1) * lg) : 0.f);
+            rsc[r] = __expf((dir ? (float)(64 - i) : (float)(i + 1)) * lg); }
+        const int t = tid >> 2; vw = __expf((dir ? (float)t : (float)(63 - t)) * lg); elast = __expf(64.0f * lg);
     } else {
 #pragma unroll
-        for (int r = 0; r < 16; ++r) { aup0[r] = P.gla_a_up[(size_t)(dir * 16 + r) * 512 + h * 128 + 2 * dp]; aup1[r] = P.gla_a_up[(size_t)(dir * 16 + r) * 512 + h * 128 + 2 * dp + 1]; }
-        bias0 = P.gla_a_bias[dir * 512 + h * 128 + 2 * dp]; bias1 = P.gla_a_bias[dir * 512 + h * 128 + 2 * dp + 1];
+        for (int r = 0; r < 4; ++r) { const int i = ti * 16 + quad * 4 + r, j0 = tj0 * 16 + l15, j1 = j0 + 16;
+            dm0[r] = (dir ? (j0 > i) : (j0 <= i)) ? 1.f : 0.f; dm1[r] = (dir ? (j1 > i) : (j1 <= i)) ? 1.f : 0.f; rsc[r] = 1.f; }
     }
     f32x4 sacc[MT][2];
 #pragma unroll
     for (int a = 0; a < MT; ++a) { sacc[a][0] = (f32x4){0.f, 0.f, 0.f, 0.f}; sacc[a][1] = (f32x4){0.f, 0.f, 0.f, 0.f}; }
+
+#define LBAR() do { asm volatile("s_waitcnt lgkmcnt(0)" ::: "memory"); __builtin_amdgcn_s_barrier(); asm volatile("" ::: "memory"); } while (0)
+    auto chunk_of = [&](int step, bool& isctx, int& cidx, int& rowbase) __attribute__((always_inline)) {
+        isctx = step < 4;
+        cidx = isctx ? (dir ? 3 - step : step) : (dir ? 63 - (step - 4) : step - 4);
+        rowbase = isctx ? NTOK + b * LC + cidx * 64 : b * SEQ + cidx * 64; };
+    u32x4 rq[NPC], rk[NPC], rv; float rel = 0.f;
+    auto issue = [&](int step) __attribute__((always_inline)) {
+        bool isctx; int cidx, rowbase; chunk_of(step, isctx, cidx, rowbase);
+#pragma unroll
+        for (int u = 0; u < NPC; ++u) { const int id = tid + NTHREADS * u, t = id / RPC, c = id % RPC;
+            rk[u] = *(const u32x4*)(ksrc + (size_t)(rowbase + t) * QLD + c * 8);
+            if (!isctx) rq[u] = *(const u32x4*)(qsrc + (size_t)(rowbase + t) * QLD + c * 8); }
+        if (tid < 256) rv = *(const u32x4*)(pall + (size_t)(rowbase + (tid >> 2)) * LDP + vcol + (tid & 3) * 8);
+        if (!RET && tid < 128) rel = ((const float*)(P.ws + WS_GEL))[(size_t)((rowbase >> 6) * 2 + dir) * 512 + h * 128 + tid];
+    };
+    issue(0);
     __syncthreads();
-
     for (int step = 0; step < 68; ++step) {
-        const bool isctx = step < 4;
-        const int cidx = isctx ? (dir ? 3 - step : step) : (dir ? 63 - (step - 4) : step - 4);
-        const int rowbase = isctx ? NTOK + b * LC + cidx * 64 : b * SEQ + cidx * 64;
-        if (RET) {
-#pragma unroll
-            for (int u = 0; u < 2; ++u) {
-                const int item = tid + NTHREADS * u, t = item >> 4, d0 = (item & 15) * 8;
-                const bf16_t* rp = pall + (size_t)(rowbase + t) * LDP;
-                const float bt = (dir ? (float)(64 - t) : (float)(t + 1)) * lg;
-                const float sk = __expf(-bt), sq = 0.0625f * __expf(bt);
-                const u32x4 ka = *(const u32x4*)(rp + kcol + d0), kb = *(const u32x4*)(rp + kcol + 128 + d0);
-                if (isctx) {
-                    u32x4 o1, o2;
-                    o1.x = pk2(bf_lo(ka.x) * sk, bf_hi(ka.x) * sk); o1.y = pk2(bf_lo(ka.y) * sk, bf_hi(ka.y) * sk); o1.z = pk2(bf_lo(ka.z) * sk, bf_hi(ka.z) * sk); o1.w = pk2(bf_lo(ka.w) * sk, bf_hi(ka.w) * sk);
-                    o2.x = pk2(bf_lo(kb.x) * sk, bf_hi(kb.x) * sk); o2.y = pk2(bf_lo(kb.y) * sk, bf_hi(kb.y) * sk); o2.z = pk2(bf_lo(kb.z) * sk, bf_hi(kb.z) * sk); o2.w = pk2(bf_lo(kb.w) * sk, bf_hi(kb.w) * sk);
-                    *(LAS u32x4*)(KD + t * PQ + d0 * 2) = o1; *(LAS u32x4*)(KD + t * PQ + (128 + d0) * 2) = o2;
-                } else {
-                    const u32x4 qa = *(const u32x4*)(rp + qcol + d0), qb = *(const u32x4*)(rp + qcol + 128 + d0);
-                    const int pos = d0 < 64 ? cidx : t, i0 = d0 & 63;
-                    const f32x4 c0 = *(LAS f32x4*)(ROPE + pos * 64 + i0), c1 = *(LAS f32x4*)(ROPE + pos * 64 + i0 + 4);
-                    const f32x4 s0 = *(LAS f32x4*)(ROPE + 4096 + pos * 64 + i0), s1 = *(LAS f32x4*)(ROPE + 4096 + pos * 64 + i0 + 4);
-                    const float cs[8] = {c0.x, c0.y, c0.z, c0.w, c1.x, c1.y, c1.z, c1.w}, sn[8] = {s0.x, s0.y, s0.z, s0.w, s1.x, s1.y, s1.z, s1.w};
-                    const unsigned kaw[4] = {ka.x, ka.y, ka.z, ka.w}, kbw[4] = {kb.x, kb.y, kb.z, kb.w}, qaw[4] = {qa.x, qa.y, qa.z, qa.w}, qbw[4] = {qb.x, qb.y, qb.z, qb.w};
-                    unsigned k1[4], k2[4], q1[4], q2[4];
-#pragma unroll
-                    for (int e = 0; e < 4; ++e) {
-                        const float ca = cs[2 * e], cb = cs[2 * e + 1], sa = sn[2 * e], sb = sn[2 * e + 1];
-                        float t1a = bf_lo(kaw[e]), t1b = bf_hi(kaw[e]), t2a = bf_lo(kbw[e]), t2b = bf_hi(kbw[e]);
-                        k1[e] = pk2((t1a * ca - t2a * sa) * sk, (t1b * cb - t2b * sb) * sk); k2[e] = pk2((t1a * sa + t2a * ca) * sk, (t1b * sb + t2b * cb) * sk);
-                        t1a = bf_lo(qaw[e]); t1b = bf_hi(qaw[e]); t2a = bf_lo(qbw[e]); t2b = bf_hi(qbw[e]);
-                        q1[e] = pk2((t1a * ca - t2a * sa) * sq, (t1b * cb - t2b * sb) * sq); q2[e] = pk2((t1a * sa + t2a * ca) * sq, (t1b * sb + t2b * cb) * sq);
-                    }
-                    *(LAS u32x4*)(KD + t * PQ + d0 * 2) = (u32x4){k1[0], k1[1], k1[2], k1[3]}; *(LAS u32x4*)(KD + t * PQ + (128 + d0) * 2) = (u32x4){k2[0], k2[1], k2[2], k2[3]};
-                    *(LAS u32x4*)(QD + t * PQ + d0 * 2) = (u32x4){q1[0], q1[1], q1[2], q1[3]}; *(LAS u32x4*)(QD + t * PQ + (128 + d0) * 2) = (u32x4){q2[0], q2[1], q2[2], q2[3]};
-                }
-            }
-            if (tid < 256) { const int t = tid >> 2, part = tid & 3; *(LAS u32x4*)(VV + t * PV + part * 16) = *(const u32x4*)(pall + (size_t)(rowbase + t) * LDP + vcol + part * 8); }
-        } else {
-            unsigned qv[8], kv[8];
-#pragma unroll
-            for (int j = 0; j < 8; ++j) { const bf16_t* rp = pall + (size_t)(rowbase + tg * 8 + j) * LDP; kv[j] = *(const unsigned*)(rp + kcol + 2 * dp); qv[j] = isctx ? 0u : *(const unsigned*)(rp + qcol + 2 * dp); }
-            if (tid < 256) { const int t = tid >> 2, part = tid & 3; *(LAS u32x4*)(VV + t * PV + part * 16) = *(const u32x4*)(pall + (size_t)(rowbase + t) * LDP + vcol + part * 8);
-                *(LAS f32x4*)(GAc + t * 16 + part * 4) = *(const f32x4*)((const float*)(P.ws + WS_GA) + (size_t)(rowbase + t) * 32 + dir * 16 + part * 4); }
-            __syncthreads();
-            float b0[8], b1[8];
-#pragma unroll
-            for (int j = 0; j < 8; ++j) { const LAS float* g = GAc + (tg * 8 + j) * 16; float z0 = bias0, z1 = bias1;
-#pragma unroll
-                for (int r = 0; r < 16; ++r) { const float gv = g[r]; z0 += gv * aup0[r]; z1 += gv * aup1[r]; }
-                b0[j] = (fminf(z0, 0.f) - __logf(1.0f + __expf(-fabsf(z0)))) * 0.0625f; b1[j] = (fminf(z1, 0.f) - __logf(1.0f + __expf(-fabsf(z1)))) * 0.0625f; }
-            float r0 = 0.f, r1 = 0.f;
-            if (dir == 0) {
-#pragma unroll
-                for (int j = 0; j < 8; ++j) { r0 += b0[j]; b0[j] = r0; r1 += b1[j]; b1[j] = r1; }
-            } else {
-#pragma unroll
-                for (int j = 7; j >= 0; --j) { r0 += b0[j]; b0[j] = r0; r1 += b1[j]; b1[j] = r1; }
-            }
-            TOT[tg * 128 + 2 * dp] = r0; TOT[tg * 128 + 2 * dp + 1] = r1;
-            __syncthreads();
-            float off0 = 0.f, off1 = 0.f, tot0 = 0.f, tot1 = 0.f;
-#pragma unroll
-            for (int g = 0; g < 8; ++g) { const float a0 = TOT[g * 128 + 2 * dp], a1 = TOT[g * 128 + 2 * dp + 1]; tot0 += a0; tot1 += a1;
-                const bool inc = dir == 0 ? (g < tg) : (g > tg); off0 += inc ? a0 : 0.f; off1 += inc ? a1 : 0.f; }
-#pragma unroll
-            for (int j = 0; j < 8; ++j) { const int t = tg * 8 + j; const float e0 = b0[j] + off0, e1 = b1[j] + off1;
-                *(LAS unsigned*)(KD + t * PQ + 4 * dp) = pk2(bf_lo(kv[j]) * __expf(-e0), bf_hi(kv[j]) * __expf(-e1));
-                if (!isctx) *(LAS unsigned*)(QD + t * PQ + 4 * dp) = pk2(bf_lo(qv[j]) * (0.08838834764831845f * __expf(e0)), bf_hi(qv[j]) * (0.08838834764831845f * __expf(e1))); }
-            if (tg == 0) { EL[2 * dp] = __expf(tot0); EL[2 * dp + 1] = __expf(tot1); }
-        }
-        __syncthreads();
+        bool isctx; int cidx, rowbase; chunk_of(step, isctx, cidx, rowbase);
+#pragma unroll
+        for (int u = 0; u < NPC; ++u) { const int id = tid + NTHREADS * u, t = id / RPC, c = id % RPC;
+            *(LAS u32x4*)(KD + t * PQ + c * 16) = rk[u]; if (!isctx) *(LAS u32x4*)(QD + t * PQ + c * 16) = rq[u]; }
+        if (tid < 256) { *(LAS u32x4*)(VV + (tid >> 2) * PV + (tid & 3) * 16) = rv;
+            if (RET) { u32x4 w; w.x = pk2(bf_lo(rv.x) * vw, bf_hi(rv.x) * vw); w.y = pk2(bf_lo(rv.y) * vw, bf_hi(rv.y) * vw); w.z = pk2(bf_lo(rv.z) * vw, bf_hi(rv.z) * vw); w.w = pk2(bf_lo(rv.w) * vw, bf_hi(rv.w) * vw);
+                *(LAS u32x4*)(VS + (tid >> 2) * PV + (tid & 3) * 16) = w; } }
+        if (!RET && tid < 128) EL[tid] = rel;
+        LBAR();
+        if (step + 1 < 68) issue(step + 1);
         f32x4 oacc = {0.f, 0.f, 0.f, 0.f};
-        const int ti = wave >> 1, tn = wave & 1;
         if (!isctx) {
-            const int tj0 = (wave & 1) * 2;
             f32x4 p0 = {0.f, 0.f, 0.f, 0.f}, p1 = p0;
 #pragma unroll
             for (int k0 = 0; k0 < DK; k0 += 32) {
@@ -461,29 +490,32 @@
             }
 #pragma unroll
             for (int r = 0; r < 4; ++r) { const int i = ti * 16 + quad * 4 + r, j0 = tj0 * 16 + l15, j1 = j0 + 16;
-                const bool m0 = dir ? (j0 > i) : (j0 <= i), m1 = dir ? (j1 > i) : (j1 <= i);
-                const unsigned w0 = pk2(m0 ? p0[r] : 0.f, 0.f), w1 = pk2(m1 ? p1[r] : 0.f, 0.f);
-                *(LAS unsigned short*)(PPb + i * PP + j0 * 2) = (unsigned short)w0; *(LAS unsigned short*)(PPb + i * PP + j1 * 2) = (unsigned short)w1; }
+                const unsigned w0 = pk2(p0[r] * dm0[r], 0.f), w1 = pk2(p1[r] * dm1[r], 0.f);
+                *(LAS unsigned short*)(PPb + i * PP + j0 * 2) = (unsigned short)w0; *(LAS unsigned short*)(PPb + i * PP + j1 * 2) = (unsigned short)w1;
+                if (RET) oacc[r] *= rsc[r]; }
         }
-        __syncthreads();
-        const bf16x8 vf0a = tr_frag(VV, PV, 0, 0, lane), vf0b = tr_frag(VV, PV, 32, 0, lane), vf1a = tr_frag(VV, PV, 0, 16, lane), vf1b = tr_frag(VV, PV, 32, 16, lane);
+        LBAR();
         if (!isctx) {
             const bf16x8 pa = *(LAS bf16x8*)(PPb + (ti * 16 + l15) * PP + (quad * 8) * 2), pb = *(LAS bf16x8*)(PPb + (ti * 16 + l15) * PP + (32 + quad * 8) * 2);
-            oacc = MFMA16(pa, tn ? vf1a : vf0a, oacc); oacc = MFMA16(pb, tn ? vf1b : vf0b, oacc);
+            const bf16x8 va = tr_frag(VV, PV, 0, tn * 16, lane), vb = tr_frag(VV, PV, 32, tn * 16, lane);
+            oacc = MFMA16(pa, va, oacc); oacc = MFMA16(pb, vb, oacc);
 #pragma unroll
             for (int r = 0; r < 4; ++r) { const int i = ti * 16 + quad * 4 + r; obase[(size_t)(rowbase + i) * D + tn * 16 + l15] = (bf16_t)(pk2(oacc[r], 0.f) & 0xffffu); }
         }
+        const bf16x8 vf0a = tr_frag(VS, PV, 0, 0, lane), vf0b = tr_frag(VS, PV, 32, 0, lane), vf1a = tr_frag(VS, PV, 0, 16, lane), vf1b = tr_frag(VS, PV, 32, 16, lane);
 #pragma unroll
         for (int a = 0; a < MT; ++a) { const int mt = wave * MT + a;
             const bf16x8 ka = tr_frag(KD, PQ, 0, mt * 16, lane), kb = tr_frag(KD, PQ, 32, mt * 16, lane);
+            if (RET) { sacc[a][0] *= elast; sacc[a][1] *= elast; }
             sacc[a][0] = MFMA16(ka, vf0a, sacc[a][0]); sacc[a][0] = MFMA16(kb, vf0b, sacc[a][0]);
             sacc[a][1] = MFMA16(ka, vf1a, sacc[a][1]); sacc[a][1] = MFMA16(kb, vf1b, sacc[a][1]);
-            const f32x4 el = *(LAS f32x4*)(EL + mt * 16 + quad * 4);
-            sacc[a][0] *= el; sacc[a][1] *= el;
+            if (!RET) { const f32x4 el = *(LAS f32x4*)(EL + mt * 16 + quad * 4); sacc[a][0] *= el; sacc[a][1] *= el; }
             u32x2 w0, w1; w0.x = pk2(sacc[a][0][0], sacc[a][0][1]); w0.y = pk2(sacc[a][0][2], sacc[a][0][3]); w1.x = pk2(sacc[a][1][0], sacc[a][1][1]); w1.y = pk2(sacc[a][1][2], sacc[a][1][3]);
             *(LAS u32x2*)(ST + (l15) * PQ + (mt * 16 + quad * 4) * 2) = w0; *(LAS u32x2*)(ST + (16 + l15) * PQ + (mt * 16 + quad * 4) * 2) = w1; }
-        __syncthreads();
-    }
+        LBAR();
+    }
+    asm volatile("s_waitcnt vmcnt(0)" ::: "memory");
+#undef LBAR
 }
 
 __device__ __forceinline__ void phase3(const Params& P, LAS unsigned char* lds) {
@@ -561,24 +593,28 @@
     cg::grid_group grid = cg::this_grid();
     unsigned char* ws = P.ws;
     const int G = gridDim.x, c = blockIdx.x;
-#define PHASE(n, ...) if (P.ph_lo <= (n) && (n) < P.ph_hi) { __VA_ARGS__; if ((n) + 1 < P.ph_hi) { asm volatile("s_waitcnt vmcnt(0)" ::: "memory"); grid.sync(); } }
+#ifndef REPEAT_PHASE
+#define REPEAT_PHASE -1
+#endif
+#define PHASE(n, ...) if (P.ph_lo <= (n) && (n) < P.ph_hi) { if ((n) == REPEAT_PHASE) { __VA_ARGS__; asm volatile("s_waitcnt vmcnt(0)" ::: "memory"); grid.sync(); } __VA_ARGS__; if ((n) + 1 < P.ph_hi) { asm volatile("s_waitcnt vmcnt(0)" ::: "memory"); grid.sync(); } }
     PHASE(0, phase0(P, lds))
     PHASE(1, phase1(P))
     PHASE(2, { pg8::Gemm g{(const bf16_t*)(ws + WS_HALL), (const bf16_t*)(ws + WS_W1T), MROWS, LDP, D}; pg8::StaticOrder S; S.init(MROWS, LDP, G, c);
                EpiP E{(bf16_t*)(ws + WS_PALL), (float*)(ws + WS_GA)}; pg8::gemm_phase(lds, g, S, E); })
-    PHASE(3, phase3(P, lds))
-    PHASE(4, phase4(P))
-    PHASE(5, { pg8::StaticOrder S; S.init(NTOK, D, G, c);
+    PHASE(3, phase25(P, lds))
+    PHASE(4, phase3(P, lds))
+    PHASE(5, phase4(P))
+    PHASE(6, { pg8::StaticOrder S; S.init(NTOK, D, G, c);
                { pg8::Gemm g{(const bf16_t*)P.out, (const bf16_t*)(ws + WS_WUR), NTOK, D, 1024}; EpiGate<0> E{(bf16_t*)(ws + WS_MERGED), (const bf16_t*)(ws + WS_PALL)}; pg8::gemm_phase(lds, g, S, E); }
                { pg8::Gemm g{(const bf16_t*)P.out + (size_t)NTOK * 1024, (const bf16_t*)(ws + WS_WUG), NTOK, D, 1024}; EpiGate<1> E{(bf16_t*)(ws + WS_MERGED), (const bf16_t*)(ws + WS_PALL)}; pg8::gemm_phase(lds, g, S, E); } })
-    PHASE(6, { pg8::Gemm g{(const bf16_t*)(ws + WS_MERGED), (const bf16_t*)(ws + WS_WOUT), NTOK, D, D}; pg8::StaticOrder S; S.init(NTOK, D, G, c);
+    PHASE(7, { pg8::Gemm g{(const bf16_t*)(ws + WS_MERGED), (const bf16_t*)(ws + WS_WOUT), NTOK, D, D}; pg8::StaticOrder S; S.init(NTOK, D, G, c);
                EpiF32 E{(float*)(ws + WS_Y), D}; pg8::gemm_phase(lds, g, S, E); })
-    PHASE(7, phase7(P))
-    PHASE(8, { pg8::Gemm g{(const bf16_t*)(ws + WS_H2), (const bf16_t*)(ws + WS_WGU), NTOK, NGU, D}; pg8::StaticOrder S; S.init(NTOK, NGU, G, c);
+    PHASE(8, phase7(P))
+    PHASE(9, { pg8::Gemm g{(const bf16_t*)(ws + WS_H2), (const bf16_t*)(ws + WS_WGU), NTOK, NGU, D}; pg8::StaticOrder S; S.init(NTOK, NGU, G, c);
                EpiSwiGLU E{(bf16_t*)(ws + WS_ACT)}; pg8::gemm_phase(lds, g, S, E); })
-    PHASE(9, { pg8::Gemm g{(const bf16_t*)(ws + WS_ACT), (const bf16_t*)(ws + WS_WD), NTOK, D, DFF}; pg8::StaticOrder S; S.init(NTOK, D, G, c);
+    PHASE(10, { pg8::Gemm g{(const bf16_t*)(ws + WS_ACT), (const bf16_t*)(ws + WS_WD), NTOK, D, DFF}; pg8::StaticOrder S; S.init(NTOK, D, G, c);
                EpiF32 E{(float*)(ws + WS_Y), D}; pg8::gemm_phase(lds, g, S, E); })
-    PHASE(10, phase10(P))
+    PHASE(11, phase10(P))
 #undef PHASE
 }
 
@@ -602,11 +638,11 @@
     for (int i = 0; i < 22; ++i) pp[i] = (const float*)d_in[i];
     p.out = (float*)d_out; p.ws = (unsigned char*)d_ws;
 #if N_LAUNCH_MODE == 1
-    p.ph_lo = 0; p.ph_hi = 11;
+    p.ph_lo = 0; p.ph_hi = 12;
     { void* args[] = {&p}; hipError_t e = hipLaunchCooperativeKernel((void*)hybrid_block_fwd, dim3(grid), dim3(NTHREADS), args, LDS_BYTES, stream);
       if (e != hipSuccess) fprintf(stderr, "cooperative launch failed: %s (grid %d)\n", hipGetErrorString(e), grid); }
 #else
-    for (int ph = 0; ph < 11; ++ph) { p.ph_lo = ph; p.ph_hi = ph + 1; void* args[] = {&p};
+    for (int ph = 0; ph < 12; ++ph) { p.ph_lo = ph; p.ph_hi = ph + 1; void* args[] = {&p};
         hipError_t e = hipLaunchCooperativeKernel((void*)hybrid_block_fwd, dim3(grid), dim3(NTHREADS), args, LDS_BYTES, stream);
         if (e != hipSuccess) fprintf(stderr, "cooperative launch %d failed: %s (grid %d)\n", ph, hipGetErrorString(e), grid); }
 #endif
```

New measurement: 1.714 ms. 8.5% less time.
